# Optimization experiments

Hardware: AMD Instinct MI355X
Metric: run time of the kernel (lower is better)

## Reference

```python
"""Hybrid chunk-causal streaming-encoder layer with Hymba-style parallel head groups.

One layer = pre-RMSNorm -> single combined input projection whose columns are
partitioned between a GLA head group (gated linear attention, chunked scan) and an
MLA head group (multi-head latent attention with low-rank KV and a decoupled rotary
key, QK-norm, block-causal chunk mask) -> concatenation of both groups' head outputs
-> single output projection -> residual; then pre-RMSNorm -> squared-ReLU MLP -> residual.

Inputs:  x (BATCH, SEQ, D_MODEL) float32, positions (BATCH, SEQ) int32 (absolute stream
         positions used by the rotary key/query part), plus per-layer parameters.
Output:  (BATCH, SEQ, D_MODEL).
"""
import jax
import jax.numpy as jnp
from jax import lax

D_MODEL = 1024
BATCH = 2
SEQ = 8192
DEPTH = 1

CHUNK = 64
QBLOCK = 128
EPS = 1e-6

GLA_HEADS = 4
GLA_DK = 64
GLA_DV = 128
GLA_GATE_RANK = 16
GLA_GATE_NORMALIZER = 16.0
GLA_LOG_GATE_MIN = -1.0

MLA_HEADS = 8
MLA_Q_RANK = 256
MLA_KV_RANK = 128
MLA_NOPE = 64
MLA_ROPE = 32
MLA_V = 64
ROPE_BASE = 10000.0

GLA_QK_W = GLA_HEADS * GLA_DK
GLA_V_W = GLA_HEADS * GLA_DV
D_PROJ = 2 * GLA_QK_W + 2 * GLA_V_W + GLA_GATE_RANK + MLA_Q_RANK + MLA_KV_RANK + MLA_ROPE
D_MIX = GLA_V_W + MLA_HEADS * MLA_V

D_FF = 4 * D_MODEL


def _rmsnorm(x, g):
    xf = x.astype(jnp.float32)
    y = xf * lax.rsqrt(jnp.mean(xf * xf, axis=-1, keepdims=True) + EPS)
    return (y * g.astype(jnp.float32)).astype(x.dtype)


def _proj_split_points():
    widths = (GLA_QK_W, GLA_QK_W, GLA_V_W, GLA_GATE_RANK, GLA_V_W, MLA_Q_RANK, MLA_KV_RANK)
    pts, acc = [], 0
    for w in widths:
        acc += w
        pts.append(acc)
    return pts


def _gla_chunked(q, k, v, log_a):
    """Gated linear attention S_t = diag(a_t) S_{t-1} + k_t^T v_t, o_t = q_t S_t,
    computed chunkwise (chunk = CHUNK). q, k, log_a: (B,S,H,DK); v: (B,S,H,DV)."""
    b_, s_, h_, dk = q.shape
    dv = v.shape[-1]
    n = s_ // CHUNK

    def to_chunks(t):
        return t.astype(jnp.float32).reshape(b_, n, CHUNK, h_, t.shape[-1]).transpose(0, 3, 1, 2, 4)

    q, k, v, log_a = to_chunks(q), to_chunks(k), to_chunks(v), to_chunks(log_a)
    cum = jnp.cumsum(log_a, axis=3)
    q_dec = q * (dk ** -0.5) * jnp.exp(cum)
    k_inv = k * jnp.exp(-cum)
    causal = jnp.tril(jnp.ones((CHUNK, CHUNK), dtype=bool))
    scores = jnp.where(causal, jnp.einsum('bhncd,bhnjd->bhncj', q_dec, k_inv), 0.0)
    o_intra = jnp.einsum('bhncj,bhnjv->bhncv', scores, v)

    cum_last = cum[:, :, :, -1, :]
    k_to_end = k * jnp.exp(cum_last[:, :, :, None, :] - cum)
    chunk_kv = jnp.einsum('bhncd,bhncv->bhndv', k_to_end, v)

    def step(state, inp):
        decay, kv = inp
        return jnp.exp(decay)[..., None] * state + kv, state

    init = jnp.zeros((b_, h_, dk, dv), jnp.float32)
    _, prev = lax.scan(step, init, (jnp.moveaxis(cum_last, 2, 0), jnp.moveaxis(chunk_kv, 2, 0)))
    prev = jnp.moveaxis(prev, 0, 2)
    o = o_intra + jnp.einsum('bhncd,bhndv->bhncv', q_dec, prev)
    return o.transpose(0, 2, 3, 1, 4).reshape(b_, s_, h_, dv)


def _rope_tables(positions):
    inv_freq = ROPE_BASE ** (-jnp.arange(0, MLA_ROPE, 2, dtype=jnp.float32) / MLA_ROPE)
    ang = positions.astype(jnp.float32)[..., None] * inv_freq
    return jnp.cos(ang)[:, :, None, :], jnp.sin(ang)[:, :, None, :]


def _apply_rope(x, cos, sin):
    half = MLA_ROPE // 2
    xf = x.astype(jnp.float32)
    x1, x2 = xf[..., :half], xf[..., half:]
    return jnp.concatenate([x1 * cos - x2 * sin, x1 * sin + x2 * cos], axis=-1).astype(x.dtype)


def _chunk_causal_attention(q, k, v):
    """Softmax attention with block-causal chunk mask, swept over QBLOCK-query blocks.
    q, k: (B,S,H,DQK); v: (B,S,H,DV) -> (B,S,H*DV)."""
    b_, s_, h_, dqk = q.shape
    dv = v.shape[-1]
    nb = s_ // QBLOCK
    scale = dqk ** -0.5
    qb = q.reshape(b_, nb, QBLOCK, h_, dqk).transpose(1, 0, 3, 2, 4)
    kh = k.transpose(0, 2, 1, 3)
    vh = v.transpose(0, 2, 1, 3)
    key_chunk = jnp.arange(s_) // CHUNK

    def one_block(args):
        q_blk, blk = args
        s = jnp.einsum('bhqd,bhkd->bhqk', q_blk, kh, preferred_element_type=jnp.float32) * scale
        q_chunk = (blk * QBLOCK + jnp.arange(QBLOCK)) // CHUNK
        mask = key_chunk[None, :] <= q_chunk[:, None]
        p = jax.nn.softmax(jnp.where(mask, s, -1e30), axis=-1)
        return jnp.einsum('bhqk,bhkv->bhqv', p.astype(vh.dtype), vh)

    out = lax.map(one_block, (qb, jnp.arange(nb)))
    return out.transpose(1, 0, 3, 2, 4).reshape(b_, s_, h_ * dv)


def setup_inputs(seed: int = 0) -> dict:
    key = jax.random.key(seed)
    ks = jax.random.split(key, 20)
    f32 = jnp.float32

    def w(k, shape, fan_in):
        return jax.random.normal(k, shape, f32) * fan_in ** -0.5

    def gain(k, shape):
        return 1.0 + 0.05 * jax.random.normal(k, shape, f32)

    x = jax.random.normal(ks[0], (BATCH, SEQ, D_MODEL), f32)
    offset = jax.random.randint(ks[1], (BATCH, 1), 0, 64, dtype=jnp.int32) * CHUNK
    positions = (offset + jnp.arange(SEQ, dtype=jnp.int32)[None, :]).astype(jnp.int32)
    return {
        'x': x,
        'positions': positions,
        'attn_norm': gain(ks[2], (DEPTH, D_MODEL)),
        'w_in': w(ks[3], (DEPTH, D_MODEL, D_PROJ), D_MODEL),
        'w_gate_up': w(ks[4], (DEPTH, GLA_GATE_RANK, GLA_QK_W), GLA_GATE_RANK),
        'b_gate': 0.1 * jax.random.normal(ks[5], (DEPTH, GLA_QK_W), f32),
        'gla_out_norm': gain(ks[6], (DEPTH, GLA_DV)),
        'q_a_norm': gain(ks[7], (DEPTH, MLA_Q_RANK)),
        'w_uq': w(ks[8], (DEPTH, MLA_Q_RANK, MLA_HEADS * (MLA_NOPE + MLA_ROPE)), MLA_Q_RANK),
        'kv_a_norm': gain(ks[9], (DEPTH, MLA_KV_RANK)),
        'w_ukv': w(ks[10], (DEPTH, MLA_KV_RANK, MLA_HEADS * (MLA_NOPE + MLA_V)), MLA_KV_RANK),
        'q_head_norm': gain(ks[11], (DEPTH, MLA_NOPE + MLA_ROPE)),
        'k_head_norm': gain(ks[12], (DEPTH, MLA_NOPE + MLA_ROPE)),
        'w_out': w(ks[13], (DEPTH, D_MIX, D_MODEL), D_MIX),
        'mlp_norm': gain(ks[14], (DEPTH, D_MODEL)),
        'w_up': w(ks[15], (DEPTH, D_MODEL, D_FF), D_MODEL),
        'w_down': w(ks[16], (DEPTH, D_FF, D_MODEL), D_FF),
    }


def reference(x, positions, attn_norm, w_in, w_gate_up, b_gate, gla_out_norm, q_a_norm, w_uq,
              kv_a_norm, w_ukv, q_head_norm, k_head_norm, w_out, mlp_norm, w_up, w_down):
    b_, s_, _ = x.shape
    cos, sin = _rope_tables(positions)
    split_pts = _proj_split_points()
    for l in range(DEPTH):
        h = _rmsnorm(x, attn_norm[l])
        z = h @ w_in[l]
        zq, zk, zv, zgate, zg, zcq, zckv, zkpe = jnp.split(z, split_pts, axis=-1)

        gq = zq.reshape(b_, s_, GLA_HEADS, GLA_DK)
        gk = zk.reshape(b_, s_, GLA_HEADS, GLA_DK)
        gv = zv.reshape(b_, s_, GLA_HEADS, GLA_DV)
        gate_logit = (zgate @ w_gate_up[l] + b_gate[l]).astype(jnp.float32)
        log_a = jnp.maximum(jax.nn.log_sigmoid(gate_logit) / GLA_GATE_NORMALIZER, GLA_LOG_GATE_MIN)
        log_a = log_a.reshape(b_, s_, GLA_HEADS, GLA_DK)
        o_gla = _gla_chunked(gq, gk, gv, log_a).astype(x.dtype)
        o_gla = _rmsnorm(o_gla, gla_out_norm[l]) * jax.nn.silu(zg.reshape(b_, s_, GLA_HEADS, GLA_DV))
        o_gla = o_gla.reshape(b_, s_, GLA_V_W)

        q = (_rmsnorm(zcq, q_a_norm[l]) @ w_uq[l]).reshape(b_, s_, MLA_HEADS, MLA_NOPE + MLA_ROPE)
        kv = (_rmsnorm(zckv, kv_a_norm[l]) @ w_ukv[l]).reshape(b_, s_, MLA_HEADS, MLA_NOPE + MLA_V)
        k_nope, v = kv[..., :MLA_NOPE], kv[..., MLA_NOPE:]
        k_pe = jnp.broadcast_to(zkpe[:, :, None, :], (b_, s_, MLA_HEADS, MLA_ROPE))
        k = jnp.concatenate([k_nope, k_pe], axis=-1)
        q = _rmsnorm(q, q_head_norm[l])
        k = _rmsnorm(k, k_head_norm[l])
        q = jnp.concatenate([q[..., :MLA_NOPE], _apply_rope(q[..., MLA_NOPE:], cos, sin)], axis=-1)
        k = jnp.concatenate([k[..., :MLA_NOPE], _apply_rope(k[..., MLA_NOPE:], cos, sin)], axis=-1)
        o_mla = _chunk_causal_attention(q, k, v)

        x = x + jnp.concatenate([o_gla, o_mla], axis=-1) @ w_out[l]

        h = _rmsnorm(x, mlp_norm[l])
        x = x + jnp.square(jax.nn.relu(h @ w_up[l])) @ w_down[l]
    return x
```

## Files before the change

kernel.hip:

```cpp
#include <hip/hip_runtime.h>
#include <cstdio>
#include <cstdint>
#ifndef DUP_MASK
#define DUP_MASK 0u
#endif
#define DUPL(k) (((DUP_MASK) >> (k)) & 1u)

constexpr int BATCH = 2, SEQ = 8192, DM = 1024, M = BATCH * SEQ;
constexpr int DPROJ = 1968, NZ = 2048, DFF = 4096;
constexpr int GH = 4, GDK = 64, GDV = 128, GRANK = 16, NCH = SEQ / 64;
constexpr int MH = 8, QRANK = 256, KVRANK = 128, NOPE = 64, ROPE = 32, MV = 64, DQK = 96;
constexpr float EPS = 1e-6f;
constexpr float QSCALE = 0.10206207261596577f * 1.4426950408889634f;
constexpr int ZC_Q = 0, ZC_K = 256, ZC_V = 512, ZC_G = 1024, ZC_CQ = 1536, ZC_CKV = 1792, ZC_KPE = 1920, ZC_GATE = 1952;
__host__ __device__ __forceinline__ size_t ztile(size_t r, int c) { return ((r >> 4) * 64 + (size_t)(c >> 5)) * 512 + (r & 15) * 32 + (c & 31); }

constexpr size_t MiB = 1u << 20;
constexpr size_t WS_CTL = 0;
constexpr size_t WS_WIN = 1 * MiB, WS_WUQ = 5 * MiB, WS_WUKV = 6 * MiB, WS_WO = 7 * MiB, WS_WUP = 9 * MiB, WS_WDN = 17 * MiB;
constexpr size_t WS_SSQ = 25 * MiB, WS_DEC = 512 * 1024, WS_COS = 26 * MiB, WS_SIN = 27 * MiB;
constexpr size_t CTL_ZERO_BYTES = 64 * 1024;
constexpr size_t WS_SSQQ = 5 * MiB + 512 * 1024, WS_SSQKV = 5 * MiB + 768 * 1024, WS_SSQPE = 6 * MiB + 512 * 1024;
constexpr size_t WS_A = 28 * MiB;
constexpr size_t WS_B = 60 * MiB;
constexpr size_t WS_Z = 92 * MiB;
constexpr size_t WS_QF = 156 * MiB, WS_AQ = 156 * MiB, WS_AKV = 164 * MiB, WS_KF = 180 * MiB, WS_VF = 204 * MiB;
constexpr size_t WS_CKV = 220 * MiB;
constexpr size_t WS_H = 92 * MiB;
constexpr size_t WS_END = 252 * MiB;

typedef unsigned short bf16;
typedef float f32x4 __attribute__((ext_vector_type(4)));
typedef unsigned u32x2 __attribute__((ext_vector_type(2)));
typedef unsigned u32x4 __attribute__((ext_vector_type(4)));

__device__ __forceinline__ float bf2f(unsigned b) { return __uint_as_float(b << 16); }
__device__ __forceinline__ unsigned f2bf(float f) { unsigned u = __float_as_uint(f); return (u + 0x7fffu + ((u >> 16) & 1u)) >> 16; }
typedef float f32x2c_t __attribute__((ext_vector_type(2))); typedef __bf16 bf16x2c_t __attribute__((ext_vector_type(2)));
__device__ __forceinline__ unsigned pk2(float lo, float hi) { f32x2c_t v = {lo, hi}; bf16x2c_t b = __builtin_convertvector(v, bf16x2c_t); return __builtin_bit_cast(unsigned, b); }
__device__ __forceinline__ float wave_sum(float v) {
#pragma unroll
    for (int o = 1; o < 64; o <<= 1) v += __shfl_xor(v, o);
    return v;
}

__device__ __forceinline__ unsigned otid() { unsigned t = threadIdx.x; asm volatile("" : "+v"(t)); return t; }

struct Ctx {
    const float* x; const int* pos; const float* attn_norm; const float* w_in; const float* w_gate_up; const float* b_gate; const float* gla_out_norm;
    const float* q_a_norm; const float* w_uq; const float* kv_a_norm; const float* w_ukv; const float* q_head_norm; const float* k_head_norm;
    const float* w_out; const float* mlp_norm; const float* w_up; const float* w_down;
    float* out; unsigned char* ws;
};
constexpr int NT = 512;

__device__ __forceinline__ int win_src_col(int n) {
    if (n < 1024) return n;
    if (n < 1536) return n - 1024 + 1040;
    if (n < 1792) return n - 1536 + 1552;
    if (n < 1920) return n - 1792 + 1808;
    if (n < 1952) return n - 1920 + 1936;
    if (n < 1968) return n - 1952 + 1024;
    return -1;
}
struct MapWin { __device__ __forceinline__ int operator()(int n) const { return win_src_col(n); } };
struct MapUq  { __device__ __forceinline__ int operator()(int n) const { const int h = n >> 7, j = n & 127; return j < DQK ? h * DQK + j : -1; } };
struct MapId  { __device__ __forceinline__ int operator()(int n) const { return n; } };
template <bool GAIN, class CMap>
__device__ __forceinline__ void p0_transpose_item(const float* W, int K, int Nsrc, int N, bf16* WT, const float* kgain, float* scr, int item, int lane, const CMap& cmap) {
    const int nblk = N / 32, kb = item / nblk, nb = item % nblk, k0 = 64 * kb, n0 = 32 * nb;
    const int sc = cmap(n0 + (lane & 31)); const float keep = sc >= 0 ? 1.f : 0.f; const int scc = sc >= 0 ? sc : 0;
    const float* wp = W + (size_t)(k0 + (lane >> 5)) * Nsrc + scc;
    float v[32];
#pragma unroll
    for (int i = 0; i < 32; ++i) v[i] = wp[(size_t)(2 * i) * Nsrc];
#pragma unroll
    for (int i = 0; i < 32; ++i) { const int kk = 2 * i + (lane >> 5); float t = v[i] * keep; if (GAIN) t *= kgain[k0 + kk]; scr[kk * 33 + (lane & 31)] = t; }
    asm volatile("s_waitcnt lgkmcnt(0)" ::: "memory");
    const int c = lane & 7;
#pragma unroll
    for (int j = 0; j < 4; ++j) { const int n = (lane >> 3) + 8 * j; const float* s = scr + (8 * c) * 33 + n;
        u32x4 o; o.x = pk2(s[0 * 33], s[1 * 33]); o.y = pk2(s[2 * 33], s[3 * 33]); o.z = pk2(s[4 * 33], s[5 * 33]); o.w = pk2(s[6 * 33], s[7 * 33]);
        *(u32x4*)(WT + ((size_t)((n0 + n) >> 4) * (K >> 5) + ((k0 + 8 * c) >> 5)) * 512 + ((n0 + n) & 15) * 32 + ((k0 + 8 * c) & 31)) = o; }
    asm volatile("s_waitcnt lgkmcnt(0)" ::: "memory");
}
__device__ __forceinline__ void p0_prologue(const Ctx& C, float* lds) {
    const size_t gt = (size_t)blockIdx.x * NT + otid(), GT = (size_t)gridDim.x * NT;
    bf16* win = (bf16*)(C.ws + WS_WIN); bf16* wuq = (bf16*)(C.ws + WS_WUQ); bf16* wukv = (bf16*)(C.ws + WS_WUKV);
    bf16* wo = (bf16*)(C.ws + WS_WO); bf16* wup = (bf16*)(C.ws + WS_WUP); bf16* wdn = (bf16*)(C.ws + WS_WDN);
    {   const int lane_ = otid() & 63, wv = otid() >> 6; float* scr = lds + wv * (64 * 33 + 32);
        const int gw_ = (int)(gt >> 6), NGW_ = (int)(GT >> 6);
        constexpr int I_IN = (DM / 64) * (NZ / 32), I_UQ = (QRANK / 64) * (1024 / 32), I_UKV = (KVRANK / 64) * (1024 / 32), I_O = (DM / 64) * (DM / 32), I_UP = (DM / 64) * (DFF / 32), I_DN = (DFF / 64) * (DM / 32);
        constexpr int NITEMS = I_IN + I_UQ + I_UKV;
        (void)wo; (void)wup; (void)wdn; (void)I_O; (void)I_UP; (void)I_DN;
        for (int it = gw_; it < NITEMS; it += NGW_) {
            int r = it;
            if (r < I_IN) { p0_transpose_item<false>(C.w_in, DM, DPROJ, NZ, win, nullptr, scr, r, lane_, MapWin{}); continue; } r -= I_IN;
            if (r < I_UQ) { p0_transpose_item<true>(C.w_uq, QRANK, MH * DQK, 1024, wuq, C.q_a_norm, scr, r, lane_, MapUq{}); continue; } r -= I_UQ;
            p0_transpose_item<true>(C.w_ukv, KVRANK, 1024, 1024, wukv, C.kv_a_norm, scr, r, lane_, MapId{});
        }
    }
    const int lane = otid() & 63; const int gw = (int)(gt >> 6), NGW = (int)(GT >> 6);
    bf16* XN = (bf16*)(C.ws + WS_A); float* COS = (float*)(C.ws + WS_COS); float* SIN = (float*)(C.ws + WS_SIN);
    f32x4 gn[4];
#pragma unroll
    for (int j = 0; j < 4; ++j) gn[j] = ((const f32x4*)C.attn_norm)[lane + 64 * j];
    for (int m = gw; m < M; m += 2 * NGW) {
        const int m2 = m + NGW;
        const f32x4* xa = (const f32x4*)(C.x + (size_t)m * DM) + lane; const f32x4* xb = (const f32x4*)(C.x + (size_t)(m2 < M ? m2 : m) * DM) + lane;
        f32x4 va[4], vb[4]; float sa = 0.f, sb = 0.f;
#pragma unroll
        for (int j = 0; j < 4; ++j) { va[j] = xa[64 * j]; vb[j] = xb[64 * j]; }
#pragma unroll
        for (int j = 0; j < 4; ++j) { sa += (va[j].x * va[j].x + va[j].y * va[j].y) + (va[j].z * va[j].z + va[j].w * va[j].w); sb += (vb[j].x * vb[j].x + vb[j].y * vb[j].y) + (vb[j].z * vb[j].z + vb[j].w * vb[j].w); }
        const float ra = rsqrtf(wave_sum(sa) * (1.f / DM) + EPS), rb = rsqrtf(wave_sum(sb) * (1.f / DM) + EPS);
        u32x2* oa = (u32x2*)(XN + (size_t)m * DM) + lane; u32x2* ob = (u32x2*)(XN + (size_t)m2 * DM) + lane;
#pragma unroll
        for (int j = 0; j < 4; ++j) { u32x2 w; w.x = pk2(va[j].x * ra * gn[j].x, va[j].y * ra * gn[j].y); w.y = pk2(va[j].z * ra * gn[j].z, va[j].w * ra * gn[j].w); oa[64 * j] = w; }
        if (m2 < M) {
#pragma unroll
            for (int j = 0; j < 4; ++j) { u32x2 w; w.x = pk2(vb[j].x * rb * gn[j].x, vb[j].y * rb * gn[j].y); w.y = pk2(vb[j].z * rb * gn[j].z, vb[j].w * rb * gn[j].w); ob[64 * j] = w; } }
    }
    for (size_t i = gt; i < (size_t)M * 16; i += GT) { const int m = (int)(i >> 4), f = (int)(i & 15);
        const float invf = exp2f(-(float)(2 * f) * (1.f / 32.f) * 13.287712379549449f);
        const float ang = (float)C.pos[m] * invf; float sn, cs; sincosf(ang, &sn, &cs); COS[i] = cs; SIN[i] = sn; }
}

__device__ __forceinline__ void p0_late_weights(const Ctx& C, float* lds) {
    const unsigned t = otid(); if (t < 256) return;
    bf16* wo = (bf16*)(C.ws + WS_WO); bf16* wup = (bf16*)(C.ws + WS_WUP); bf16* wdn = (bf16*)(C.ws + WS_WDN);
    const int lane_ = t & 63, wv = (t >> 6) - 4; float* scr = lds + wv * (64 * 33 + 32);
    const int gw_ = (int)blockIdx.x * 4 + wv, NGW_ = (int)gridDim.x * 4;
    constexpr int I_O = (DM / 64) * (DM / 32), I_UP = (DM / 64) * (DFF / 32), I_DN = (DFF / 64) * (DM / 32);
    for (int it = gw_; it < I_O + I_UP + I_DN; it += NGW_) {
        int r = it;
        if (r < I_UP) { p0_transpose_item<true>(C.w_up, DM, DFF, DFF, wup, C.mlp_norm, scr, r, lane_, MapId{}); continue; } r -= I_UP;
        if (r < I_DN) { p0_transpose_item<false>(C.w_down, DFF, DM, DM, wdn, nullptr, scr, r, lane_, MapId{}); continue; } r -= I_DN;
        p0_transpose_item<false>(C.w_out, DM, DM, DM, wo, nullptr, scr, r, lane_, MapId{});
    }
}

__device__ __forceinline__ void unpack8(const u32x4 w, float (&v)[8]) { v[0] = bf2f(w.x & 0xffffu); v[1] = bf2f(w.x >> 16); v[2] = bf2f(w.y & 0xffffu); v[3] = bf2f(w.y >> 16);
    v[4] = bf2f(w.z & 0xffffu); v[5] = bf2f(w.z >> 16); v[6] = bf2f(w.w & 0xffffu); v[7] = bf2f(w.w >> 16); }
__device__ __forceinline__ u32x4 pack8(const float (&v)[8]) { u32x4 w; w.x = pk2(v[0], v[1]); w.y = pk2(v[2], v[3]); w.z = pk2(v[4], v[5]); w.w = pk2(v[6], v[7]); return w; }
constexpr float LOG2E = 1.4426950408889634f, LN2 = 0.6931471805599453f;
__device__ __forceinline__ float fexp(float x) { return __builtin_amdgcn_exp2f(x * LOG2E); }
__device__ __forceinline__ float log_gate(float gl) { const float ls = fminf(gl, 0.f) - LN2 * __builtin_amdgcn_logf(1.f + fexp(-fabsf(gl))); return fmaxf(ls * (1.f / 16.f), -1.f); }
__device__ __forceinline__ float silu_f(float g) { return g * __builtin_amdgcn_rcpf(1.f + fexp(-g)); }
__device__ __forceinline__ void gla_scan(const Ctx& C) {
    const float* CKV = (const float*)(C.ws + WS_CKV); const float* DEC = (const float*)(C.ws + WS_DEC); bf16* PREV = (bf16*)(C.ws + WS_A);
    if (otid() >= 256) return;
    for (int e = blockIdx.x * 256 + otid(); e < BATCH * GH * 128 * 64; e += gridDim.x * 256) {
        const int d = e & 63, v = (e >> 6) & 127, bh = e >> 13; float st = 0.f;
        for (int n0 = 0; n0 < NCH; n0 += 16) {
            float cv[16], dv[16];
#pragma unroll
            for (int i = 0; i < 16; ++i) { const size_t u = (size_t)bh * NCH + n0 + i; cv[i] = CKV[(u * 128 + v) * 64 + d]; dv[i] = DEC[u * 64 + d]; }
#pragma unroll
            for (int i = 0; i < 16; ++i) { const size_t u = (size_t)bh * NCH + n0 + i; PREV[(u * 128 + v) * 64 + d] = (bf16)f2bf(st); st = dv[i] * st + cv[i]; }
        }
    }
}

namespace att {
typedef short bf16x8 __attribute__((ext_vector_type(8)));
typedef short s16x4 __attribute__((ext_vector_type(4)));
typedef float f32x16 __attribute__((ext_vector_type(16)));
typedef __attribute__((address_space(3))) const char* lds_cptr;
constexpr int KSLOT = 12288, VSLOT = 8192, LDS_K = 0, LDS_V = 3 * KSLOT, LDS_WS = LDS_V + 3 * VSLOT, LDS_OST = LDS_WS + 8 * 256, LDS_TOTAL = LDS_OST + 8 * 4096;
constexpr int QP = MH * DQK, VP = MH * MV;
#define ATT_SBAR() __builtin_amdgcn_sched_barrier(0)
__device__ __forceinline__ int crow(int r, int hi) { return (r & 3) + 8 * (r >> 2) + 4 * hi; }
__device__ __forceinline__ void glds16(const void* gsrc, unsigned lds_dst) { unsigned keep;
    asm volatile("s_mov_b32 %0, m0\n\ts_mov_b32 m0, %2\n\ts_nop 0\n\tglobal_load_lds_dwordx4 %1, off\n\ts_mov_b32 m0, %0" : "=&s"(keep) : "v"(gsrc), "s"(lds_dst) : "memory"); }
typedef float f32x2_t __attribute__((ext_vector_type(2))); typedef __bf16 bf16x2_t __attribute__((ext_vector_type(2)));
__device__ __forceinline__ unsigned cvtpk_s(float lo, float hi) { f32x2_t v = {lo, hi}; bf16x2_t b = __builtin_convertvector(v, bf16x2_t); return __builtin_bit_cast(unsigned, b); }
typedef short att_v4i16 __attribute__((ext_vector_type(4)));
__device__ __forceinline__ s16x4 vtr(lds_cptr p) { return __builtin_bit_cast(s16x4, __builtin_amdgcn_ds_read_tr16_b64_v4i16((__attribute__((address_space(3))) att_v4i16*)p)); }
#define ATT_MX3(a, b, c) __builtin_fmaxf(__builtin_fmaxf((a), (b)), (c))
__device__ __forceinline__ float rowmax(const f32x16& p0, const f32x16& p1) {
    float a = ATT_MX3(p0[0], p0[1], p1[0]), b = ATT_MX3(p0[2], p0[3], p1[1]); a = ATT_MX3(a, p1[2], p1[3]);
#pragma unroll
    for (int r = 4; r < 16; r += 4) { a = ATT_MX3(a, p0[r], p0[r + 1]); b = ATT_MX3(b, p0[r + 2], p0[r + 3]); a = ATT_MX3(a, p1[r], p1[r + 1]); b = ATT_MX3(b, p1[r + 2], p1[r + 3]); }
    float m = __builtin_fmaxf(a, b); auto rr = __builtin_amdgcn_permlane32_swap(__float_as_uint(m), __float_as_uint(m), false, false);
    return __builtin_fmaxf(__uint_as_float(rr[0]), __uint_as_float(rr[1])); }
__device__ __forceinline__ void pv(f32x16* o, int vb, bf16x8 pa0, bf16x8 pa1, bf16x8 pa2, bf16x8 pa3) {
#pragma unroll
    for (int d0 = 0; d0 < 2; ++d0) { s16x4 lo[4], hi[4];
#pragma unroll
        for (int ks = 0; ks < 4; ++ks) {
            asm volatile("ds_read_b64_tr_b16 %0,%1 offset:%c2" : "=&v"(lo[ks]) : "v"(vb), "i"(d0 * 4096 + ks * 1024) : "memory");
            asm volatile("ds_read_b64_tr_b16 %0,%1 offset:%c2" : "=&v"(hi[ks]) : "v"(vb), "i"(d0 * 4096 + ks * 1024 + 512) : "memory"); }
        asm volatile("s_waitcnt lgkmcnt(0)" ::: "memory"); ATT_SBAR();
#define ATT_PK(k) (bf16x8){lo[k][0], lo[k][1], lo[k][2], lo[k][3], hi[k][0], hi[k][1], hi[k][2], hi[k][3]}
        o[d0] = __builtin_amdgcn_mfma_f32_32x32x16_bf16(pa0, ATT_PK(0), o[d0], 0, 0, 0);
        o[d0] = __builtin_amdgcn_mfma_f32_32x32x16_bf16(pa1, ATT_PK(1), o[d0], 0, 0, 0);
        o[d0] = __builtin_amdgcn_mfma_f32_32x32x16_bf16(pa2, ATT_PK(2), o[d0], 0, 0, 0);
        o[d0] = __builtin_amdgcn_mfma_f32_32x32x16_bf16(pa3, ATT_PK(3), o[d0], 0, 0, 0);
#undef ATT_PK
    }
}
#define ATT_WAIT_BAR0() asm volatile("s_waitcnt vmcnt(0) lgkmcnt(0)\n\ts_barrier" ::: "memory")
template <int THRL, bool NOMAX>
__device__ __forceinline__ void attn_unit(int b, int h, int qb, const bf16* Q, const bf16* K, const bf16* V, bf16* O, char* shm) {
    const int tid = threadIdx.x, lane = tid & 63, r32 = lane & 31, hi = lane >> 5; const int wid = __builtin_amdgcn_readfirstlane(tid >> 6);
    const long rowbase = (long)b * SEQ; const int q0 = qb * 256; const int NTL = 4 * qb + 4, tmax = 4 * qb + (wid >> 1);
    const bf16* Qw = Q + (rowbase + q0 + wid * 32) * QP + h * DQK;
    const long bh = (long)b * MH + h;
    const bf16* ksrc0 = K + (bh * 128 * 12 + wid) * 512 + lane * 8;
    const bf16* ksrc1 = K + (bh * 128 * 12 + 8 + (wid & 3)) * 512 + lane * 8;
    const bf16* vsrc = V + (bh * 128 * 2 + (wid >> 2)) * 2048 + (16 * (wid & 3) + (lane >> 2)) * 32 + (lane & 3) * 8;
    const unsigned lds0 = (unsigned)(uintptr_t)shm;
    const unsigned kdst0 = lds0 + LDS_K + wid * 1024, kdst1 = lds0 + LDS_K + (8 + (wid & 3)) * 1024, vdst = lds0 + LDS_V + wid * 1024;
    float* wsf = (float*)(shm + LDS_WS) + wid * 64;
#define ATT_DMA(t, s) do { glds16(ksrc0 + (long)(t) * 6144, (unsigned)__builtin_amdgcn_readfirstlane(kdst0 + (s) * KSLOT)); \
        if (wid < 4) glds16(ksrc1 + (long)(t) * 6144, (unsigned)__builtin_amdgcn_readfirstlane(kdst1 + (s) * KSLOT)); \
        glds16(vsrc + (long)(t) * 4096, (unsigned)__builtin_amdgcn_readfirstlane(vdst + (s) * VSLOT)); } while (0)
    ATT_DMA(0, 0);
    bf16x8 qr[6];
#pragma unroll
    for (int d0 = 0; d0 < 6; ++d0) qr[d0] = *reinterpret_cast<const bf16x8*>(&Qw[(long)r32 * QP + d0 * 16 + hi * 8]);
    asm volatile("" :: "v"(qr[0]), "v"(qr[1]), "v"(qr[2]), "v"(qr[3]), "v"(qr[4]), "v"(qr[5]));
    float mhat = 0.f, l_reg = 0.f; f32x16 o[2]; o[0] = f32x16{}; o[1] = f32x16{}; f32x16 negm = f32x16{}; if constexpr (!NOMAX) asm volatile("" : "+v"(negm));
    const lds_cptr shm3 = (lds_cptr)shm;
    const int vlane = ((lane >> 4) & 1) * 32 + (lane & 3) * 8 + (4 * hi + ((lane & 15) >> 2)) * 64;
    u32x4 pw0 = (u32x4){0u, 0u, 0u, 0u}, pw1 = pw0, pw2 = pw0, pw3 = pw0;
    s16x4 vlo[8], vhi[8]; f32x16 p0 = f32x16{}, p1 = f32x16{};
#define ATT_KRD(slot, d0) do { ka[slot] = *(const __attribute__((address_space(3))) bf16x8*)(kp + (d0) * 2048); kb[slot] = *(const __attribute__((address_space(3))) bf16x8*)(kp + (d0) * 2048 + 512); } while (0)
#define ATT_VRD(i) do { vlo[i] = vtr(vp + (((i) >> 2) * 4096 + ((i) & 3) * 1024)); vhi[i] = vtr(vp + (((i) >> 2) * 4096 + ((i) & 3) * 1024 + 512)); } while (0)
#define ATT_QK(s) do { \
        const lds_cptr kp = shm3 + LDS_K + (s) * KSLOT + hi * 1024 + r32 * 16; const lds_cptr vp = shm3 + LDS_V + (s) * VSLOT + vlane; \
        bf16x8 ka[3], kb[3]; \
        ATT_KRD(0, 0); ATT_KRD(1, 1); ATT_SBAR(); \
        ATT_KRD(2, 2); p0 = __builtin_amdgcn_mfma_f32_32x32x16_bf16(ka[0], qr[0], negm, 0, 0, 0); p1 = __builtin_amdgcn_mfma_f32_32x32x16_bf16(kb[0], qr[0], negm, 0, 0, 0); ATT_VRD(0); ATT_VRD(1); ATT_SBAR(); \
        ATT_KRD(0, 3); p0 = __builtin_amdgcn_mfma_f32_32x32x16_bf16(ka[1], qr[1], p0, 0, 0, 0); p1 = __builtin_amdgcn_mfma_f32_32x32x16_bf16(kb[1], qr[1], p1, 0, 0, 0); ATT_VRD(2); ATT_VRD(3); ATT_SBAR(); \
        ATT_KRD(1, 4); p0 = __builtin_amdgcn_mfma_f32_32x32x16_bf16(ka[2], qr[2], p0, 0, 0, 0); p1 = __builtin_amdgcn_mfma_f32_32x32x16_bf16(kb[2], qr[2], p1, 0, 0, 0); ATT_VRD(4); ATT_VRD(5); ATT_SBAR(); \
        ATT_KRD(2, 5); p0 = __builtin_amdgcn_mfma_f32_32x32x16_bf16(ka[0], qr[3], p0, 0, 0, 0); p1 = __builtin_amdgcn_mfma_f32_32x32x16_bf16(kb[0], qr[3], p1, 0, 0, 0); ATT_VRD(6); ATT_VRD(7); ATT_SBAR(); \
        p0 = __builtin_amdgcn_mfma_f32_32x32x16_bf16(ka[1], qr[4], p0, 0, 0, 0); p1 = __builtin_amdgcn_mfma_f32_32x32x16_bf16(kb[1], qr[4], p1, 0, 0, 0); ATT_SBAR(); \
        p0 = __builtin_amdgcn_mfma_f32_32x32x16_bf16(ka[2], qr[5], p0, 0, 0, 0); p1 = __builtin_amdgcn_mfma_f32_32x32x16_bf16(kb[2], qr[5], p1, 0, 0, 0); ATT_SBAR(); \
    } while (0)
#define ATT_SM(t) do { \
        if constexpr (!NOMAX) { const float rm = rowmax(p0, p1); \
        if ((t) == 0) { mhat = rm; \
            _Pragma("unroll") for (int r = 0; r < 16; ++r) { p0[r] -= rm; p1[r] -= rm; } \
            _Pragma("unroll") for (int r = 0; r < 16; ++r) negm[r] = -mhat; \
            asm volatile("" : "+v"(negm)); \
        } else if (__any(rm > (float)THRL)) { const float dl = __builtin_fmaxf(rm, 0.f); mhat += dl; \
            _Pragma("unroll") for (int r = 0; r < 16; ++r) { p0[r] -= dl; p1[r] -= dl; } \
            _Pragma("unroll") for (int r = 0; r < 16; ++r) negm[r] = -mhat; \
            asm volatile("" : "+v"(negm)); \
            const float f = __builtin_amdgcn_exp2f(-dl); l_reg *= f; if (hi == 0) wsf[r32] = f; \
            asm volatile("s_waitcnt lgkmcnt(0)" ::: "memory"); \
            _Pragma("unroll") for (int d_ = 0; d_ < 2; ++d_) _Pragma("unroll") for (int r = 0; r < 16; ++r) o[d_][r] *= wsf[crow(r, hi)]; } } \
        float sa0, sa1, sa2, sa3;        \
        p0[0] = __builtin_amdgcn_exp2f(p0[0]); p1[0] = __builtin_amdgcn_exp2f(p1[0]); p0[1] = __builtin_amdgcn_exp2f(p0[1]); p1[1] = __builtin_amdgcn_exp2f(p1[1]); \
        _Pragma("unroll") for (int r = 2; r < 16; r += 2) { p0[r] = __builtin_amdgcn_exp2f(p0[r]); p1[r] = __builtin_amdgcn_exp2f(p1[r]); p0[r + 1] = __builtin_amdgcn_exp2f(p0[r + 1]); p1[r + 1] = __builtin_amdgcn_exp2f(p1[r + 1]); \
            if (r == 2) { asm("v_add_f32 %0, %1, %2" : "=v"(sa0) : "v"(p0[0]), "v"(p0[2])); asm("v_add_f32 %0, %1, %2" : "=v"(sa1) : "v"(p1[0]), "v"(p1[2])); asm("v_add_f32 %0, %1, %2" : "=v"(sa2) : "v"(p0[1]), "v"(p0[3])); asm("v_add_f32 %0, %1, %2" : "=v"(sa3) : "v"(p1[1]), "v"(p1[3])); } \
            else { asm("v_add_f32 %0, %0, %1" : "+v"(sa0) : "v"(p0[r])); asm("v_add_f32 %0, %0, %1" : "+v"(sa1) : "v"(p1[r])); asm("v_add_f32 %0, %0, %1" : "+v"(sa2) : "v"(p0[r + 1])); asm("v_add_f32 %0, %0, %1" : "+v"(sa3) : "v"(p1[r + 1])); } } \
        l_reg += (sa0 + sa1) + (sa2 + sa3); \
        pw0 = (u32x4){cvtpk_s(p0[0], p0[1]), cvtpk_s(p0[2], p0[3]), cvtpk_s(p0[4], p0[5]), cvtpk_s(p0[6], p0[7])}; \
        pw1 = (u32x4){cvtpk_s(p0[8], p0[9]), cvtpk_s(p0[10], p0[11]), cvtpk_s(p0[12], p0[13]), cvtpk_s(p0[14], p0[15])}; \
        pw2 = (u32x4){cvtpk_s(p1[0], p1[1]), cvtpk_s(p1[2], p1[3]), cvtpk_s(p1[4], p1[5]), cvtpk_s(p1[6], p1[7])}; \
        pw3 = (u32x4){cvtpk_s(p1[8], p1[9]), cvtpk_s(p1[10], p1[11]), cvtpk_s(p1[12], p1[13]), cvtpk_s(p1[14], p1[15])}; \
    } while (0)
#define ATT_VFR(i) (bf16x8){vlo[i][0], vlo[i][1], vlo[i][2], vlo[i][3], vhi[i][0], vhi[i][1], vhi[i][2], vhi[i][3]}
#define ATT_PV(s) do { ATT_SBAR(); \
        o[0] = __builtin_amdgcn_mfma_f32_32x32x16_bf16(__builtin_bit_cast(bf16x8, pw0), ATT_VFR(0), o[0], 0, 0, 0); o[1] = __builtin_amdgcn_mfma_f32_32x32x16_bf16(__builtin_bit_cast(bf16x8, pw0), ATT_VFR(4), o[1], 0, 0, 0); \
        o[0] = __builtin_amdgcn_mfma_f32_32x32x16_bf16(__builtin_bit_cast(bf16x8, pw1), ATT_VFR(1), o[0], 0, 0, 0); o[1] = __builtin_amdgcn_mfma_f32_32x32x16_bf16(__builtin_bit_cast(bf16x8, pw1), ATT_VFR(5), o[1], 0, 0, 0); \
        o[0] = __builtin_amdgcn_mfma_f32_32x32x16_bf16(__builtin_bit_cast(bf16x8, pw2), ATT_VFR(2), o[0], 0, 0, 0); o[1] = __builtin_amdgcn_mfma_f32_32x32x16_bf16(__builtin_bit_cast(bf16x8, pw2), ATT_VFR(6), o[1], 0, 0, 0); \
        o[0] = __builtin_amdgcn_mfma_f32_32x32x16_bf16(__builtin_bit_cast(bf16x8, pw3), ATT_VFR(3), o[0], 0, 0, 0); o[1] = __builtin_amdgcn_mfma_f32_32x32x16_bf16(__builtin_bit_cast(bf16x8, pw3), ATT_VFR(7), o[1], 0, 0, 0); \
    } while (0)
    int s_cur = 0, s_prev = 2;
    if (wid < 4) __builtin_amdgcn_s_setprio(1);
    if (wid < 4) {
        for (int t = 0; t < NTL; ++t) {
            ATT_WAIT_BAR0();
            const int s_next = (s_cur == 2) ? 0 : s_cur + 1;
            if (t + 1 < NTL) ATT_DMA(t + 1, s_next);
            if (t >= 1 && t - 1 <= tmax) { ATT_SM(t - 1); ATT_PV(s_prev); }
            if (t <= tmax) ATT_QK(s_cur);
            asm volatile("" : "+v"(o[0]), "+v"(o[1]), "+v"(p0), "+v"(p1));
            s_prev = s_cur; s_cur = s_next;
        }
        if (NTL - 1 <= tmax) { ATT_SM(NTL - 1); ATT_PV(s_prev); }
    } else {
        for (int t = 0; t < NTL; ++t) {
            ATT_WAIT_BAR0();
            const int s_next = (s_cur == 2) ? 0 : s_cur + 1;
            if (t + 1 < NTL) ATT_DMA(t + 1, s_next);
            if (t >= 1 && t - 1 <= tmax) ATT_PV(s_prev);
            if (t <= tmax) { ATT_QK(s_cur); ATT_SM(t); }
            asm volatile("" : "+v"(o[0]), "+v"(o[1]));
            s_prev = s_cur; s_cur = s_next;
        }
        if (NTL - 1 <= tmax) ATT_PV(s_prev);
    }
    __builtin_amdgcn_s_setprio(0);
    { auto rr = __builtin_amdgcn_permlane32_swap(__float_as_uint(l_reg), __float_as_uint(l_reg), false, false); l_reg = __uint_as_float(rr[0]) + __uint_as_float(rr[1]); }
    if (hi == 0) wsf[32 + r32] = l_reg;
    asm volatile("s_waitcnt lgkmcnt(0)" ::: "memory");
    float rli[16];
#pragma unroll
    for (int r = 0; r < 16; ++r) rli[r] = __builtin_amdgcn_rcpf(wsf[32 + crow(r, hi)]);
    const long orow0 = rowbase + q0 + wid * 32; const int ocol0 = 512 + h * MV;
    { bf16* stg = (bf16*)(shm + LDS_OST) + wid * 2048;
#pragma unroll
        for (int r = 0; r < 16; ++r) { const int orow = crow(r, hi);
#pragma unroll
            for (int d0 = 0; d0 < 2; ++d0) stg[orow * 64 + d0 * 32 + r32] = (bf16)f2bf(o[d0][r] * rli[r]); }
        asm volatile("s_waitcnt lgkmcnt(0)" ::: "memory");
#pragma unroll
        for (int i = 0; i < 4; ++i) { const int row = i * 8 + (lane >> 3), ch = lane & 7; const u32x4 v = *(const u32x4*)(stg + row * 64 + ch * 8); const long r = orow0 + row; const int c = ocol0 + ch * 8;
            *(u32x4*)(O + ((r >> 4) * 32 + (c >> 5)) * 512 + (r & 15) * 32 + (c & 31)) = v; } }
    asm volatile("s_waitcnt lgkmcnt(0)\n\ts_barrier" ::: "memory");
#undef ATT_DMA
#undef ATT_QK
#undef ATT_SM
#undef ATT_KRD
#undef ATT_VRD
#undef ATT_VFR
#undef ATT_PV
}
__device__ __forceinline__ void attn_phase(const Ctx& C, char* lds) {
    const bf16* QF = (const bf16*)(C.ws + WS_QF); const bf16* KF = (const bf16*)(C.ws + WS_KF); const bf16* VF = (const bf16*)(C.ws + WS_VF); bf16* O = (bf16*)(C.ws + WS_B);
    const int G = (int)gridDim.x, bx = (int)blockIdx.x; const int vcu = (G % 8 == 0) ? (bx % 8) * (G / 8) + bx / 8 : bx;
    float gq = 0.f, gk = 0.f;
    for (int i = (int)(threadIdx.x & 63); i < DQK; i += 64) { gq = __builtin_fmaxf(gq, __builtin_fabsf(C.q_head_norm[i])); gk = __builtin_fmaxf(gk, __builtin_fabsf(C.k_head_norm[i])); }
#pragma unroll
    for (int o = 32; o >= 1; o >>= 1) { gq = __builtin_fmaxf(gq, __shfl_xor(gq, o)); gk = __builtin_fmaxf(gk, __shfl_xor(gk, o)); }
    const float sbound = 9.7980f * 1.4427f * 1.02f * gq * gk;
    const bool nomax = __builtin_amdgcn_readfirstlane((int)(sbound < 64.f)) != 0;
    for (int i = vcu; i < BATCH * MH * 32; i += G) { const int bh = (i & 255) >> 4, s = i & 15, qb = (i < 256) ? 31 - s : s;
        if (nomax) attn_unit<8, true>(bh >> 3, bh & 7, qb, QF, KF, VF, O, lds); else attn_unit<8, false>(bh >> 3, bh & 7, qb, QF, KF, VF, O, lds); }
    __syncthreads();
}
}

namespace gla {
using att::bf16x8; using att::s16x4; using att::f32x16; using att::lds_cptr; using att::crow; using att::cvtpk_s;
constexpr int L_VIMG = 0, L_QIMG = 16384, L_KIMG = 24576, L_WT = 32768, L_OBUF = 36864, OLD = 132, L_WG = 73728, L_BG = L_WG + 16384;
#define GLA_BAR() asm volatile("s_waitcnt lgkmcnt(0)\n\ts_barrier" ::: "memory")
__device__ __forceinline__ void stage_gate(const Ctx& C, unsigned char* lds) {
    const int tid = threadIdx.x;
#pragma unroll
    for (int i = 0; i < 2; ++i) *(f32x4*)(lds + L_WG + (tid + NT * i) * 16) = *(const f32x4*)(C.w_gate_up + (tid + NT * i) * 4);
    if (tid < 64) *(f32x4*)(lds + L_BG + tid * 16) = *(const f32x4*)(C.b_gate + tid * 4);
}
__device__ __forceinline__ void cum_rows(const u32x4 g0, const u32x4 g1, int h, const unsigned char* lds, float (&cum)[8], float (&tot)[8]) {
    const int tid = threadIdx.x, lane = tid & 63; const int wv = __builtin_amdgcn_readfirstlane(tid >> 6);
    float zg[16];
    { float a[8], b[8]; unpack8(g0, a); unpack8(g1, b);
#pragma unroll
      for (int j = 0; j < 8; ++j) { zg[j] = a[j]; zg[8 + j] = b[j]; } }
    float x[8];
    { const f32x4 b0 = *(const f32x4*)(lds + L_BG + (h * 64 + 8 * wv) * 4), b1 = *(const f32x4*)(lds + L_BG + (h * 64 + 8 * wv + 4) * 4);
      x[0] = b0.x; x[1] = b0.y; x[2] = b0.z; x[3] = b0.w; x[4] = b1.x; x[5] = b1.y; x[6] = b1.z; x[7] = b1.w; }
#pragma unroll
    for (int gh = 0; gh < 2; ++gh) { f32x4 w0[8], w1[8];
#pragma unroll
        for (int g = 0; g < 8; ++g) { w0[g] = *(const f32x4*)(lds + L_WG + ((gh * 8 + g) * 256 + h * 64 + 8 * wv) * 4); w1[g] = *(const f32x4*)(lds + L_WG + ((gh * 8 + g) * 256 + h * 64 + 8 * wv + 4) * 4); }
#pragma unroll
        for (int g = 0; g < 8; ++g) { const float z = zg[gh * 8 + g];
            x[0] += z * w0[g].x; x[1] += z * w0[g].y; x[2] += z * w0[g].z; x[3] += z * w0[g].w; x[4] += z * w1[g].x; x[5] += z * w1[g].y; x[6] += z * w1[g].z; x[7] += z * w1[g].w; } }
#pragma unroll
    for (int j = 0; j < 8; ++j) x[j] = log_gate(x[j]);
#define GLA_DPP(v, ctrl, rmask) __builtin_bit_cast(float, __builtin_amdgcn_update_dpp(0, __builtin_bit_cast(int, (v)), (ctrl), (rmask), 0xF, true))
#pragma unroll
    for (int j = 0; j < 8; ++j) { float v = x[j];
        v += GLA_DPP(v, 0x111, 0xF); v += GLA_DPP(v, 0x112, 0xF); v += GLA_DPP(v, 0x114, 0xF); v += GLA_DPP(v, 0x118, 0xF);
        v += GLA_DPP(v, 0x142, 0xA); v += GLA_DPP(v, 0x143, 0xC);
        cum[j] = v; tot[j] = __builtin_bit_cast(float, __builtin_amdgcn_readlane(__builtin_bit_cast(int, v), 63)); }
#undef GLA_DPP
}
__device__ __forceinline__ void trfrag4(int base, bf16x8 (&f)[4]) {
    s16x4 lo[4], hi[4];
#pragma unroll
    for (int ks = 0; ks < 4; ++ks) {
        asm volatile("ds_read_b64_tr_b16 %0,%1 offset:%c2" : "=&v"(lo[ks]) : "v"(base), "i"(ks * 1024) : "memory");
        asm volatile("ds_read_b64_tr_b16 %0,%1 offset:%c2" : "=&v"(hi[ks]) : "v"(base), "i"(ks * 1024 + 512) : "memory"); }
    asm volatile("s_waitcnt lgkmcnt(0)" ::: "memory"); __builtin_amdgcn_sched_barrier(0);
#pragma unroll
    for (int ks = 0; ks < 4; ++ks) f[ks] = (bf16x8){lo[ks][0], lo[ks][1], lo[ks][2], lo[ks][3], hi[ks][0], hi[ks][1], hi[ks][2], hi[ks][3]};
}
struct Raw { u32x4 q, k, v0, v1, g0, g1, z0, z1; bf16x8 pf[4]; };
template <bool P2>
__device__ __forceinline__ void load_raw(const Ctx& C, int u, Raw& R) {
    const bf16* Z = (const bf16*)(C.ws + WS_Z); const bf16* PREV = (const bf16*)(C.ws + WS_A);
    const int tid = threadIdx.x, lane = tid & 63, r32 = lane & 31, hi = lane >> 5, c = tid >> 3, dc = tid & 7; const int wv = __builtin_amdgcn_readfirstlane(tid >> 6);
    const int n = u % NCH, h = (u / NCH) % GH, b = u / (NCH * GH); const int row0 = b * SEQ + n * 64;
    const size_t rl_ = (size_t)(row0 + lane);
    R.k = *(const u32x4*)(Z + ztile(rl_, ZC_K + h * 64 + 8 * wv)); R.g0 = *(const u32x4*)(Z + ztile(rl_, ZC_GATE)); R.g1 = *(const u32x4*)(Z + ztile(rl_, ZC_GATE + 8));
    { const int j = tid >> 4, cc = tid & 15; R.v0 = *(const u32x4*)(Z + ztile((size_t)(row0 + j), ZC_V + h * 128 + cc * 8)); R.v1 = *(const u32x4*)(Z + ztile((size_t)(row0 + 32 + j), ZC_V + h * 128 + cc * 8)); }
    if (P2) { R.q = *(const u32x4*)(Z + ztile(rl_, ZC_Q + h * 64 + 8 * wv)); const size_t rc_ = (size_t)(row0 + c); R.z0 = *(const u32x4*)(Z + ztile(rc_, ZC_G + h * 128 + 16 * dc)); R.z1 = *(const u32x4*)(Z + ztile(rc_, ZC_G + h * 128 + 16 * dc + 8));
        const int cb = wv & 3;
#pragma unroll
        for (int s = 0; s < 4; ++s) R.pf[s] = *(const bf16x8*)(PREV + ((size_t)u * 128 + 32 * cb + r32) * 64 + 16 * s + 8 * hi); }
}
__device__ __forceinline__ void store_vimg(const Raw& R, unsigned char* lds) {
    const int tid = threadIdx.x, j = tid >> 4, cc = tid & 15;
    *(u32x4*)(lds + L_VIMG + (cc >> 2) * 4096 + j * 64 + (cc & 3) * 16) = R.v0; *(u32x4*)(lds + L_VIMG + (cc >> 2) * 4096 + (32 + j) * 64 + (cc & 3) * 16) = R.v1;
}
__device__ __forceinline__ void pass1(const Ctx& C, unsigned char* lds) {
    float* CKV = (float*)(C.ws + WS_CKV); float* DEC = (float*)(C.ws + WS_DEC);
    const int tid = threadIdx.x, lane = tid & 63, r32 = lane & 31, hi = lane >> 5, c = tid >> 3, dc = tid & 7; const int wv = __builtin_amdgcn_readfirstlane(tid >> 6);
    const unsigned lds0 = (unsigned)(uintptr_t)lds; const int lpart = ((lane >> 4) & 1) * 32 + (lane & 3) * 8 + (4 * hi + ((lane & 15) >> 2)) * 64;
    const int NU = BATCH * GH * NCH, G = (int)gridDim.x;
    __syncthreads(); stage_gate(C, lds);
    Raw cur; if ((int)blockIdx.x < NU) load_raw<false>(C, (int)blockIdx.x, cur);
    for (int u = blockIdx.x; u < NU; u += G) {
        const int h = (u / NCH) % GH;
        Raw nxt = cur; if (u + G < NU) load_raw<false>(C, u + G, nxt);
        GLA_BAR();
        store_vimg(cur, lds);
        float kv[8]; unpack8(cur.k, kv);
        float cum[8], tot[8]; cum_rows(cur.g0, cur.g1, h, lds, cum, tot);
#pragma unroll
        for (int j = 0; j < 8; ++j) kv[j] *= fexp(tot[j] - cum[j]);
        *(u32x4*)(lds + L_QIMG + (wv >> 2) * 4096 + lane * 64 + (wv & 3) * 16) = pack8(kv);
        if (lane == 63) {
#pragma unroll
            for (int j = 0; j < 8; ++j) DEC[(size_t)u * 64 + 8 * wv + j] = fexp(tot[j]); }
        GLA_BAR();
        const int vb = wv >> 1, db = wv & 1;
        bf16x8 af[4], bfr[4]; trfrag4((int)(lds0 + L_VIMG + vb * 4096) + lpart, af); trfrag4((int)(lds0 + L_QIMG + db * 4096) + lpart, bfr);
        f32x16 o = f32x16{};
#pragma unroll
        for (int ks = 0; ks < 4; ++ks) o = __builtin_amdgcn_mfma_f32_32x32x16_bf16(af[ks], bfr[ks], o, 0, 0, 0);
#pragma unroll
        for (int r = 0; r < 16; ++r) CKV[((size_t)u * 128 + 32 * vb + crow(r, hi)) * 64 + 32 * db + r32] = o[r];
        cur = nxt;
    }
    __syncthreads();
}
__device__ __forceinline__ void pass2(const Ctx& C, unsigned char* lds) {
    bf16* MIX = (bf16*)(C.ws + WS_B);
    const int tid = threadIdx.x, lane = tid & 63, r32 = lane & 31, hi = lane >> 5, c = tid >> 3, dc = tid & 7; const int wv = __builtin_amdgcn_readfirstlane(tid >> 6);
    const unsigned lds0 = (unsigned)(uintptr_t)lds; const int lpart = ((lane >> 4) & 1) * 32 + (lane & 3) * 8 + (4 * hi + ((lane & 15) >> 2)) * 64;
    const lds_cptr L3 = (lds_cptr)lds; float* obuf = (float*)(lds + L_OBUF);
    const int rb = wv >> 2, cb = wv & 3;
    const int NU = BATCH * GH * NCH, G = (int)gridDim.x;
    f32x4 gn[4];
#pragma unroll
    for (int i = 0; i < 4; ++i) gn[i] = *(const f32x4*)(C.gla_out_norm + 16 * dc + 4 * i);
    __syncthreads(); stage_gate(C, lds);
    Raw cur; if ((int)blockIdx.x < NU) load_raw<true>(C, (int)blockIdx.x, cur);
    for (int u = blockIdx.x; u < NU; u += G) {
        const int n = u % NCH, h = (u / NCH) % GH, b = u / (NCH * GH); const int row0 = b * SEQ + n * 64;
        Raw nxt = cur; if (u + G < NU) load_raw<true>(C, u + G, nxt);
        GLA_BAR();
        store_vimg(cur, lds);
        float qv[8], kv[8]; unpack8(cur.q, qv); unpack8(cur.k, kv);
        float cum[8], tot[8]; cum_rows(cur.g0, cur.g1, h, lds, cum, tot);
#pragma unroll
        for (int j = 0; j < 8; ++j) { qv[j] *= 0.125f * fexp(cum[j]); kv[j] *= fexp(-cum[j]); }
        *(u32x4*)(lds + L_QIMG + wv * 1024 + lane * 16) = pack8(qv); *(u32x4*)(lds + L_KIMG + wv * 1024 + lane * 16) = pack8(kv);
        GLA_BAR();
        bf16x8 qr[4];
#pragma unroll
        for (int s = 0; s < 4; ++s) qr[s] = *(const __attribute__((address_space(3))) bf16x8*)(L3 + L_QIMG + (2 * s + hi) * 1024 + (32 * rb + r32) * 16);
        f32x16 p0 = f32x16{}, p1 = f32x16{};
#pragma unroll
        for (int s = 0; s < 4; ++s) { const lds_cptr kp = L3 + L_KIMG + (2 * s + hi) * 1024 + r32 * 16;
            const bf16x8 a0 = *(const __attribute__((address_space(3))) bf16x8*)(kp), a1 = *(const __attribute__((address_space(3))) bf16x8*)(kp + 512);
            p0 = __builtin_amdgcn_mfma_f32_32x32x16_bf16(a0, qr[s], p0, 0, 0, 0); p1 = __builtin_amdgcn_mfma_f32_32x32x16_bf16(a1, qr[s], p1, 0, 0, 0); }
        const int cq = 32 * rb + r32;
#pragma unroll
        for (int r = 0; r < 16; ++r) { const int j = crow(r, hi); p0[r] = (j <= cq) ? p0[r] : 0.f; p1[r] = (j + 32 <= cq) ? p1[r] : 0.f; }
        u32x4 pw0, pw1, pw2, pw3;
        pw0 = (u32x4){cvtpk_s(p0[0], p0[1]), cvtpk_s(p0[2], p0[3]), cvtpk_s(p0[4], p0[5]), cvtpk_s(p0[6], p0[7])};
        pw1 = (u32x4){cvtpk_s(p0[8], p0[9]), cvtpk_s(p0[10], p0[11]), cvtpk_s(p0[12], p0[13]), cvtpk_s(p0[14], p0[15])};
        pw2 = (u32x4){cvtpk_s(p1[0], p1[1]), cvtpk_s(p1[2], p1[3]), cvtpk_s(p1[4], p1[5]), cvtpk_s(p1[6], p1[7])};
        pw3 = (u32x4){cvtpk_s(p1[8], p1[9]), cvtpk_s(p1[10], p1[11]), cvtpk_s(p1[12], p1[13]), cvtpk_s(p1[14], p1[15])};
        __builtin_amdgcn_sched_barrier(0);
        bf16x8 vf[4]; trfrag4((int)(lds0 + L_VIMG + cb * 4096) + lpart, vf);
        f32x16 o = f32x16{};
        o = __builtin_amdgcn_mfma_f32_32x32x16_bf16(__builtin_bit_cast(bf16x8, pw0), vf[0], o, 0, 0, 0);
        o = __builtin_amdgcn_mfma_f32_32x32x16_bf16(__builtin_bit_cast(bf16x8, pw1), vf[1], o, 0, 0, 0);
        o = __builtin_amdgcn_mfma_f32_32x32x16_bf16(__builtin_bit_cast(bf16x8, pw2), vf[2], o, 0, 0, 0);
        o = __builtin_amdgcn_mfma_f32_32x32x16_bf16(__builtin_bit_cast(bf16x8, pw3), vf[3], o, 0, 0, 0);
#pragma unroll
        for (int s = 0; s < 4; ++s) o = __builtin_amdgcn_mfma_f32_32x32x16_bf16(qr[s], cur.pf[s], o, 0, 0, 0);
#pragma unroll
        for (int r = 0; r < 16; ++r) obuf[(32 * rb + crow(r, hi)) * OLD + 32 * cb + r32] = o[r];
        GLA_BAR();
        { float ov[16];
#pragma unroll
            for (int i = 0; i < 4; ++i) { const f32x4 t = *(const f32x4*)(obuf + c * OLD + 16 * dc + 4 * i); ov[4 * i] = t.x; ov[4 * i + 1] = t.y; ov[4 * i + 2] = t.z; ov[4 * i + 3] = t.w; }
            float ss = 0.f;
#pragma unroll
            for (int i = 0; i < 16; ++i) ss += ov[i] * ov[i];
            ss += __shfl_xor(ss, 1); ss += __shfl_xor(ss, 2); ss += __shfl_xor(ss, 4);
            const float rn = rsqrtf(ss * (1.f / GDV) + EPS); const size_t row = (size_t)(row0 + c);
            float g0[8], g1[8]; unpack8(cur.z0, g0); unpack8(cur.z1, g1);
            const float gv[16] = {gn[0].x, gn[0].y, gn[0].z, gn[0].w, gn[1].x, gn[1].y, gn[1].z, gn[1].w, gn[2].x, gn[2].y, gn[2].z, gn[2].w, gn[3].x, gn[3].y, gn[3].z, gn[3].w};
            float w0[8], w1[8];
#pragma unroll
            for (int i = 0; i < 8; ++i) { w0[i] = ov[i] * rn * gv[i] * silu_f(g0[i]); w1[i] = ov[8 + i] * rn * gv[8 + i] * silu_f(g1[i]); }
            { const int c0 = h * 128 + 16 * dc; bf16* mp = MIX + ((row >> 4) * 32 + (c0 >> 5)) * 512 + (row & 15) * 32 + (c0 & 31);
              *(u32x4*)mp = pack8(w0); *(u32x4*)(mp + 8) = pack8(w1); } }
        cur = nxt;
    }
    __syncthreads();
}
#undef GLA_BAR
}

namespace pg8 {
#define PG8_LAS __attribute__((address_space(3)))
typedef unsigned short bf16_t;
typedef short bf16x8 __attribute__((ext_vector_type(8)));
typedef float f32x4 __attribute__((ext_vector_type(4)));
typedef unsigned u32x4 __attribute__((ext_vector_type(4)));
constexpr int BM = 256, BK = 64, HALF = 128, HTB = HALF * BK * 2  , STAGE_BYTES = 8 * HTB, NXCD = 8, WGM = 8;

__host__ __device__ __forceinline__ int lds_byte(int r, int c) { const int st = (r >> 4) * 2 + (c >> 5), rr = r & 15, cc = c & 31, ob = rr * 64 + cc * 2; return st * 1024 + (ob ^ (((ob >> 9) & 1) << 5)); }
__host__ __device__ __forceinline__ void stage_rc(int b, int& R, int& C) { const int st = b / 1024, sb = b % 1024, swz = sb ^ (((sb >> 9) & 1) << 5); R = (st >> 1) * 16 + swz / 64; C = (st & 1) * 32 + (swz % 64) / 2; }
__host__ __device__ __forceinline__ int perm32(int rho) { const int n = rho >> 4, i = rho & 15; return 8 * (i >> 2) + 4 * n + (i & 3); }

struct Unit { int pm, pn; };
struct Gemm { const bf16_t* A; const bf16_t* Bt; int M, N, K, lda; bool ta, tb; };

struct StaticOrder {
    int nM, nN, nwg, G, c;
    __host__ __device__ void init(int M, int N, int G_, int c_) { nM = M / BM; nN = N / BM; nwg = nM * nN; G = G_; c = c_; }
    __host__ __device__ bool next(int i, Unit& u) const {
        const long L = (long)i * G + c; if (L >= nwg) return false;
        int wgid = (int)L; { const int q = nwg / NXCD, r = nwg % NXCD, xcd = wgid % NXCD, off = wgid / NXCD; wgid = (xcd < r ? xcd * (q + 1) : r * (q + 1) + (xcd - r) * q) + off; }
        const int nig = WGM * nN, gid = wgid / nig, fm = gid * WGM, gsz = (nM - fm) < WGM ? (nM - fm) : WGM;
        u.pm = fm + ((wgid % nig) % gsz); u.pn = (wgid % nig) / gsz; return true;
    }
    __device__ __forceinline__ void a_ready(const Unit&) const {}
    __device__ __forceinline__ void done(const Unit&) const {}
};

__device__ __forceinline__ unsigned cvt_pk_bf16(float lo, float hi) { unsigned r; asm volatile("v_cvt_pk_bf16_f32 %0, %1, %2" : "=v"(r) : "v"(lo), "v"(hi)); return r; }
typedef float f32x2 __attribute__((ext_vector_type(2)));
__device__ __forceinline__ void st16_wt(void* p, u32x4 v) { asm volatile("global_store_dwordx4 %0, %1, off sc1\n\ts_nop 1" :: "v"(p), "v"(v) : "memory"); }
typedef unsigned u32x2v __attribute__((ext_vector_type(2)));
struct EpiBf16 {
    static constexpr bool PERM = true, AFTER_DRAIN = false; static constexpr int PROBE_BIT = 26;
    bf16_t* O; int ldc;
    __device__ __forceinline__ void operator()(const f32x4 (&acc)[2][2][4][2], const Unit& u, int wr, int wc, int fr, int fq) const {
        const int row0 = u.pm * BM + wr * 64 + fr, col0 = u.pn * BM + wc * 32 + 8 * fq;
#pragma unroll
        for (int ai = 0; ai < 2; ++ai)
#pragma unroll
            for (int m = 0; m < 4; ++m) { bf16_t* rowp = O + (size_t)(row0 + ai * HALF + m * 16) * ldc + col0;
#pragma unroll
                for (int bj = 0; bj < 2; ++bj) { const f32x4 v0 = acc[ai][bj][m][0], v1 = acc[ai][bj][m][1];
                    u32x4 w; w.x = cvt_pk_bf16(v0[0], v0[1]); w.y = cvt_pk_bf16(v0[2], v0[3]); w.z = cvt_pk_bf16(v1[0], v1[1]); w.w = cvt_pk_bf16(v1[2], v1[3]);
                    *(u32x4*)(rowp + bj * HALF) = w; } }
    }
};
struct EpiZ {
    static constexpr bool PERM = true, AFTER_DRAIN = false; static constexpr int PROBE_BIT = 27;
    bf16_t* O; int ldc; float* ssqq; float* ssqkv; float* ssqpe;
    __device__ __forceinline__ void operator()(const f32x4 (&acc)[2][2][4][2], const Unit& u, int wr, int wc, int fr, int fq) const {
        const int row0 = u.pm * BM + wr * 64 + fr, col0 = u.pn * BM + wc * 32 + 8 * fq;
#pragma unroll
        for (int ai = 0; ai < 2; ++ai)
#pragma unroll
            for (int m = 0; m < 4; ++m) { const int r = row0 + ai * HALF + m * 16; bf16_t* rowp = O + ((size_t)(r >> 4) * (ldc >> 5) + (col0 >> 5)) * 512 + (r & 15) * 32 + (col0 & 31); float sq[2];
#pragma unroll
                for (int bj = 0; bj < 2; ++bj) { const f32x4 v0 = acc[ai][bj][m][0], v1 = acc[ai][bj][m][1];
                    u32x4 w; w.x = cvt_pk_bf16(v0[0], v0[1]); w.y = cvt_pk_bf16(v0[2], v0[3]); w.z = cvt_pk_bf16(v1[0], v1[1]); w.w = cvt_pk_bf16(v1[2], v1[3]);
                    st16_wt(rowp + bj * 4 * 512, w);
                    sq[bj] = ((v0[0] * v0[0] + v0[1] * v0[1]) + (v0[2] * v0[2] + v0[3] * v0[3])) + ((v1[0] * v1[0] + v1[1] * v1[1]) + (v1[2] * v1[2] + v1[3] * v1[3])); }
                if (u.pn == 6) { float s = sq[0] + sq[1]; s += __shfl_xor(s, 16); s += __shfl_xor(s, 32); if (fq == 0) ssqq[(size_t)r * 4 + wc] = s; }
                else if (u.pn == 7) { float s = sq[0]; s += __shfl_xor(s, 16); s += __shfl_xor(s, 32); if (fq == 0) ssqkv[(size_t)r * 4 + wc] = s;
                    if (wc == 0) { float t = sq[1]; t += __shfl_xor(t, 16); t += __shfl_xor(t, 32); if (fq == 0) ssqpe[r] = t; } } }
    }
};
struct EpiQ {
    static constexpr bool PERM = false, AFTER_DRAIN = true; static constexpr int PROBE_BIT = 25;
    const float* ssqq; const float* gq; const float* cosT; const float* sinT; bf16_t* QF; float eps, qscale;
    __device__ __forceinline__ void fused(f32x4 (&acc)[2][2][4][2], const Unit& u, int wr, int wc, int fr, int fq, PG8_LAS unsigned char* lds, int wid, int lane) const {
        PG8_LAS float* P = (PG8_LAS float*)lds;
        f32x4 s4A[2][4];
#pragma unroll
        for (int ai = 0; ai < 2; ++ai)
#pragma unroll
            for (int m = 0; m < 4; ++m) s4A[ai][m] = *(const f32x4*)(ssqq + (size_t)(u.pm * BM + ai * HALF + wr * 64 + m * 16 + fr) * 4);
        __builtin_amdgcn_sched_barrier(0);
#pragma unroll
        for (int ai = 0; ai < 2; ++ai)
#pragma unroll
            for (int m = 0; m < 4; ++m) { const int rl = ai * HALF + wr * 64 + m * 16 + fr; const f32x4 s4 = s4A[ai][m];
                const float ra = __builtin_amdgcn_rsqf(((s4[0] + s4[1]) + (s4[2] + s4[3])) * (1.0f / 256.0f) + eps);
#pragma unroll
                for (int bj = 0; bj < 2; ++bj) { float s = 0.f;
#pragma unroll
                    for (int n = 0; n < 2; ++n) { const f32x4 v = acc[ai][bj][m][n] * ra; acc[ai][bj][m][n] = v; s += (v[0] * v[0] + v[1] * v[1]) + (v[2] * v[2] + v[3] * v[3]); }
                    s += __shfl_xor(s, 16); s += __shfl_xor(s, 32);
                    if (fq == 0) P[(rl * 2 + bj) * 4 + wc] = s; } }
        asm volatile("s_waitcnt lgkmcnt(0)" ::: "memory"); __builtin_amdgcn_s_barrier(); asm volatile("" ::: "memory");
        PG8_LAS unsigned char* ST = lds + 8192;
        if (wc < 3) {
            const int j0 = wc * 32 + 4 * fq; const f32x4 g0 = *(const f32x4*)(gq + j0), g1 = *(const f32x4*)(gq + j0 + 16);
            f32x4 csA[2][4], snA[2][4];
#pragma unroll
            for (int ai = 0; ai < 2; ++ai)
#pragma unroll
                for (int m = 0; m < 4; ++m) { const size_t r = (size_t)(u.pm * BM + ai * HALF + wr * 64 + m * 16 + fr); csA[ai][m] = (f32x4){1.f, 1.f, 1.f, 1.f}; snA[ai][m] = (f32x4){0.f, 0.f, 0.f, 0.f};
                    if (wc == 2) { csA[ai][m] = *(const f32x4*)(cosT + r * 16 + 4 * fq); snA[ai][m] = *(const f32x4*)(sinT + r * 16 + 4 * fq); } }
            __builtin_amdgcn_sched_barrier(0);
#pragma unroll
            for (int ai = 0; ai < 2; ++ai)
#pragma unroll
                for (int m = 0; m < 4; ++m) { const int rl = ai * HALF + wr * 64 + m * 16 + fr; const f32x4 cs = csA[ai][m], sn = snA[ai][m];
#pragma unroll
                    for (int bj = 0; bj < 2; ++bj) { const f32x4 p = *(const PG8_LAS f32x4*)(P + (rl * 2 + bj) * 4);
                        const float rh = qscale * __builtin_amdgcn_rsqf(((p[0] + p[1]) + (p[2] + p[3])) * (1.0f / 96.0f) + eps);
                        const f32x4 a = acc[ai][bj][m][0] * rh * g0, b = acc[ai][bj][m][1] * rh * g1;
                        f32x4 o0 = a, o1 = b; if (wc == 2) { o0 = a * cs - b * sn; o1 = a * sn + b * cs; }
                        PG8_LAS unsigned char* dst = ST + rl * 400 + (bj * 96 + j0) * 2;
                        u32x2v w0, w1; w0.x = cvt_pk_bf16(o0[0], o0[1]); w0.y = cvt_pk_bf16(o0[2], o0[3]); w1.x = cvt_pk_bf16(o1[0], o1[1]); w1.y = cvt_pk_bf16(o1[2], o1[3]);
                        *(PG8_LAS u32x2v*)dst = w0; *(PG8_LAS u32x2v*)(dst + 32) = w1; }
                    }
        }
        asm volatile("s_waitcnt lgkmcnt(0)" ::: "memory"); __builtin_amdgcn_s_barrier(); asm volatile("" ::: "memory");
        { const int tid = wid * 64 + lane;
#pragma unroll
            for (int i = 0; i < 12; ++i) { const int idx = tid + 512 * i, row = idx / 24, ch = idx - row * 24;
                st16_wt(QF + (size_t)(u.pm * BM + row) * 768 + (2 * u.pn) * 96 + ch * 8, *(const PG8_LAS u32x4*)(ST + row * 400 + ch * 16)); } }
    }
};
struct EpiKV {
    static constexpr bool PERM = false, AFTER_DRAIN = true; static constexpr int PROBE_BIT = 24;
    const float* ssqkv; const float* ssqpe; const float* gk; const float* cosT; const float* sinT; const bf16_t* Z; bf16_t* KF; bf16_t* VF; float eps;
    __device__ __forceinline__ void fused(f32x4 (&acc)[2][2][4][2], const Unit& u, int wr, int wc, int fr, int fq, PG8_LAS unsigned char* lds, int wid, int lane) const {
        PG8_LAS float* P = (PG8_LAS float*)lds;
        f32x4 s4A[2][4];
#pragma unroll
        for (int ai = 0; ai < 2; ++ai)
#pragma unroll
            for (int m = 0; m < 4; ++m) s4A[ai][m] = *(const f32x4*)(ssqkv + (size_t)(u.pm * BM + ai * HALF + wr * 64 + m * 16 + fr) * 4);
        __builtin_amdgcn_sched_barrier(0);
#pragma unroll
        for (int ai = 0; ai < 2; ++ai)
#pragma unroll
            for (int m = 0; m < 4; ++m) { const int rl = ai * HALF + wr * 64 + m * 16 + fr; const f32x4 s4 = s4A[ai][m];
                const float ra = __builtin_amdgcn_rsqf(((s4[0] + s4[1]) + (s4[2] + s4[3])) * (1.0f / 128.0f) + eps);
#pragma unroll
                for (int bj = 0; bj < 2; ++bj) { float s = 0.f;
#pragma unroll
                    for (int n = 0; n < 2; ++n) { const f32x4 v = acc[ai][bj][m][n] * ra; acc[ai][bj][m][n] = v; s += (v[0] * v[0] + v[1] * v[1]) + (v[2] * v[2] + v[3] * v[3]); }
                    if (wc < 2) { s += __shfl_xor(s, 16); s += __shfl_xor(s, 32); if (fq == 0) P[(rl * 2 + bj) * 2 + wc] = s; } } }
        asm volatile("s_waitcnt lgkmcnt(0)" ::: "memory"); __builtin_amdgcn_s_barrier(); asm volatile("" ::: "memory");
        const int j0 = wc * 32 + 4 * fq;
        PG8_LAS unsigned char* ST = lds + 8192;
        if (wc < 2) {
            const f32x4 g0 = *(const f32x4*)(gk + j0), g1 = *(const f32x4*)(gk + j0 + 16);
            float pesA[2][4];
#pragma unroll
            for (int ai = 0; ai < 2; ++ai)
#pragma unroll
                for (int m = 0; m < 4; ++m) pesA[ai][m] = ssqpe[(size_t)(u.pm * BM + ai * HALF + wr * 64 + m * 16 + fr)];
            __builtin_amdgcn_sched_barrier(0);
#pragma unroll
            for (int ai = 0; ai < 2; ++ai)
#pragma unroll
                for (int m = 0; m < 4; ++m) { const int rl = ai * HALF + wr * 64 + m * 16 + fr; const float pes = pesA[ai][m];
#pragma unroll
                    for (int bj = 0; bj < 2; ++bj) { const float rk = __builtin_amdgcn_rsqf((P[(rl * 2 + bj) * 2] + P[(rl * 2 + bj) * 2 + 1] + pes) * (1.0f / 96.0f) + eps);
                        const f32x4 o0 = acc[ai][bj][m][0] * rk * g0, o1 = acc[ai][bj][m][1] * rk * g1; PG8_LAS unsigned char* dst = ST + rl * 400 + (bj * 96 + j0) * 2;
                        u32x2v w0, w1; w0.x = cvt_pk_bf16(o0[0], o0[1]); w0.y = cvt_pk_bf16(o0[2], o0[3]); w1.x = cvt_pk_bf16(o1[0], o1[1]); w1.y = cvt_pk_bf16(o1[2], o1[3]);
                        *(PG8_LAS u32x2v*)dst = w0; *(PG8_LAS u32x2v*)(dst + 32) = w1; }
                    asm volatile("" ::: "memory"); }
        } else {
#pragma unroll
            for (int ai = 0; ai < 2; ++ai)
#pragma unroll
                for (int m = 0; m < 4; ++m) { const int rl = ai * HALF + wr * 64 + m * 16 + fr; const size_t r = (size_t)(u.pm * BM + rl);
#pragma unroll
                    for (int bj = 0; bj < 2; ++bj) { const f32x4 o0 = acc[ai][bj][m][0], o1 = acc[ai][bj][m][1];
                        bf16_t* dst = VF + (((((size_t)(u.pm >> 5) * 8 + 2 * u.pn + bj) * 128 + (u.pm & 31) * 4 + (rl >> 6)) * 2 + (wc - 2)) * 64 + (rl & 63)) * 32 + 4 * fq;
                        u32x2v w0, w1; w0.x = cvt_pk_bf16(o0[0], o0[1]); w0.y = cvt_pk_bf16(o0[2], o0[3]); w1.x = cvt_pk_bf16(o1[0], o1[1]); w1.y = cvt_pk_bf16(o1[2], o1[3]);
                        *(u32x2v*)dst = w0; *(u32x2v*)(dst + 16) = w1; }
                    asm volatile("" ::: "memory"); }
            if (wc == 2) {
                const f32x4 g0 = *(const f32x4*)(gk + 64 + 4 * fq), g1 = *(const f32x4*)(gk + 80 + 4 * fq);
#pragma unroll
                for (int ai = 0; ai < 2; ++ai) {
                    float pesB[4]; u32x2v xaB[4], xbB[4]; f32x4 csB[4], snB[4];
#pragma unroll
                    for (int m = 0; m < 4; ++m) { const size_t r = (size_t)(u.pm * BM + ai * HALF + wr * 64 + m * 16 + fr); pesB[m] = ssqpe[r];
                        xaB[m] = *(const u32x2v*)(Z + ((r >> 4) * 64 + 60) * 512 + (r & 15) * 32 + 4 * fq); xbB[m] = *(const u32x2v*)(Z + ((r >> 4) * 64 + 60) * 512 + (r & 15) * 32 + 16 + 4 * fq);
                        csB[m] = *(const f32x4*)(cosT + r * 16 + 4 * fq); snB[m] = *(const f32x4*)(sinT + r * 16 + 4 * fq); }
                    __builtin_amdgcn_sched_barrier(0);
#pragma unroll
                    for (int m = 0; m < 4; ++m) { const int rl = ai * HALF + wr * 64 + m * 16 + fr; const float pes = pesB[m];
                        const u32x2v xa = xaB[m], xb = xbB[m];
                        const f32x4 x1 = (f32x4){__uint_as_float(xa.x << 16), __uint_as_float(xa.x & 0xffff0000u), __uint_as_float(xa.y << 16), __uint_as_float(xa.y & 0xffff0000u)};
                        const f32x4 x2 = (f32x4){__uint_as_float(xb.x << 16), __uint_as_float(xb.x & 0xffff0000u), __uint_as_float(xb.y << 16), __uint_as_float(xb.y & 0xffff0000u)};
                        const f32x4 cs = csB[m], sn = snB[m];
#pragma unroll
                        for (int bj = 0; bj < 2; ++bj) { const float rk = __builtin_amdgcn_rsqf((P[(rl * 2 + bj) * 2] + P[(rl * 2 + bj) * 2 + 1] + pes) * (1.0f / 96.0f) + eps);
                            const f32x4 a = x1 * rk * g0, b = x2 * rk * g1, o0 = a * cs - b * sn, o1 = a * sn + b * cs; PG8_LAS unsigned char* dst = ST + rl * 400 + (bj * 96 + 64 + 4 * fq) * 2;
                            u32x2v w0, w1; w0.x = cvt_pk_bf16(o0[0], o0[1]); w0.y = cvt_pk_bf16(o0[2], o0[3]); w1.x = cvt_pk_bf16(o1[0], o1[1]); w1.y = cvt_pk_bf16(o1[2], o1[3]);
                            *(PG8_LAS u32x2v*)dst = w0; *(PG8_LAS u32x2v*)(dst + 32) = w1; } }
                    asm volatile("" ::: "memory"); }
            }
        }
        asm volatile("s_waitcnt lgkmcnt(0)" ::: "memory"); __builtin_amdgcn_s_barrier(); asm volatile("" ::: "memory");
        { const int tid = wid * 64 + lane;
#pragma unroll
            for (int i = 0; i < 12; ++i) { const int idx = tid + 512 * i, ch = idx >> 8, row = idx & 255, hd = 2 * u.pn + (ch >= 12 ? 1 : 0), c = ch >= 12 ? ch - 12 : ch;
                st16_wt(KF + (((((size_t)(u.pm >> 5) * 8 + hd) * 128 + (u.pm & 31) * 4 + (row >> 6)) * 12 + c) * 64 + (row & 63)) * 8, *(const PG8_LAS u32x4*)(ST + row * 400 + ch * 16)); } }
    }
};
struct EpiOutProjG {
    static constexpr bool PERM = false, AFTER_DRAIN = false; static constexpr int PROBE_BIT = 28;
    const float* x; float* x1; bf16_t* x1b; float* ssq;
    __device__ __forceinline__ void operator()(const f32x4 (&acc)[2][2][4][2], const Unit& u, int wr, int wc, int fr, int fq) const {
        const int col0 = u.pn * BM + wc * 32 + 4 * fq;
#pragma unroll
        for (int ai = 0; ai < 2; ++ai) {
            f32x4 xr[4][2][2];
#pragma unroll
            for (int m = 0; m < 4; ++m) { const size_t off = (size_t)(u.pm * BM + ai * HALF + wr * 64 + m * 16 + fr) * 1024 + col0;
#pragma unroll
                for (int bj = 0; bj < 2; ++bj)
#pragma unroll
                    for (int n = 0; n < 2; ++n) xr[m][bj][n] = *(const f32x4*)(x + off + bj * HALF + n * 16); }
            __builtin_amdgcn_sched_barrier(0);
#pragma unroll
            for (int m = 0; m < 4; ++m) { const int r = u.pm * BM + ai * HALF + wr * 64 + m * 16 + fr; const size_t off = (size_t)r * 1024 + col0; float s = 0.f;
#pragma unroll
                for (int bj = 0; bj < 2; ++bj)
#pragma unroll
                    for (int n = 0; n < 2; ++n) { const f32x4 t = xr[m][bj][n] + acc[ai][bj][m][n];
                        u32x2v w; w.x = cvt_pk_bf16(t[0], t[1]); w.y = cvt_pk_bf16(t[2], t[3]);
                        *(u32x2v*)(x1b + ((size_t)(r >> 4) * 32 + ((col0 >> 5) + 4 * bj)) * 512 + (r & 15) * 32 + (col0 & 31) + 16 * n) = w;
                        s += (t[0] * t[0] + t[1] * t[1]) + (t[2] * t[2] + t[3] * t[3]); }
                s += __shfl_xor(s, 16); s += __shfl_xor(s, 32);
                if (fq == 0) ssq[(size_t)r * 16 + u.pn * 4 + wc] = s; }
            asm volatile("" ::: "memory"); }
    }
};
struct EpiUpG {
    static constexpr bool PERM = true, AFTER_DRAIN = false; static constexpr int PROBE_BIT = 29;
    const PG8_LAS float* rtab; bf16_t* H;
    __device__ __forceinline__ void operator()(const f32x4 (&acc)[2][2][4][2], const Unit& u, int wr, int wc, int fr, int fq) const { (*this)(acc, u, wr, wc, fr, fq, 0); }
    __device__ __forceinline__ void operator()(const f32x4 (&acc)[2][2][4][2], const Unit& u, int wr, int wc, int fr, int fq, int ui) const {
        const int row0 = u.pm * BM + wr * 64 + fr, col0 = u.pn * BM + wc * 32 + 8 * fq;
#pragma unroll
        for (int ai = 0; ai < 2; ++ai)
#pragma unroll
            for (int m = 0; m < 4; ++m) { const int r = row0 + ai * HALF + m * 16;
                const float rstd = rtab[(ui & 3) * 256 + wr * 64 + fr + ai * HALF + m * 16];
                bf16_t* rowp = H + ((size_t)(r >> 4) * 128 + (col0 >> 5)) * 512 + (r & 15) * 32 + (col0 & 31);
#pragma unroll
                for (int bj = 0; bj < 2; ++bj) { f32x4 v0 = acc[ai][bj][m][0] * rstd, v1 = acc[ai][bj][m][1] * rstd;
#pragma unroll
                    for (int e = 0; e < 4; ++e) { v0[e] = __builtin_fmaxf(v0[e], 0.f); v1[e] = __builtin_fmaxf(v1[e], 0.f); }
                    v0 = v0 * v0; v1 = v1 * v1;
                    u32x4 w; w.x = cvt_pk_bf16(v0[0], v0[1]); w.y = cvt_pk_bf16(v0[2], v0[3]); w.z = cvt_pk_bf16(v1[0], v1[1]); w.w = cvt_pk_bf16(v1[2], v1[3]);
                    st16_wt(rowp + bj * 4 * 512, w); } }
    }
};
struct EpiDownG {
    static constexpr bool PERM = false, AFTER_DRAIN = false; static constexpr int PROBE_BIT = 30;
    const bf16_t* x1b; float* out;
    __device__ __forceinline__ void operator()(const f32x4 (&acc)[2][2][4][2], const Unit& u, int wr, int wc, int fr, int fq) const {
        const int col0 = u.pn * BM + wc * 32 + 4 * fq;
        u32x2v xw[2][4][2][2];
#pragma unroll
        for (int ai = 0; ai < 2; ++ai)
#pragma unroll
            for (int m = 0; m < 4; ++m) { const size_t off = (size_t)(u.pm * BM + ai * HALF + wr * 64 + m * 16 + fr) * 1024 + col0;
#pragma unroll
                for (int bj = 0; bj < 2; ++bj)
#pragma unroll
                    for (int n = 0; n < 2; ++n) { const int r_ = u.pm * BM + ai * HALF + wr * 64 + m * 16 + fr; xw[ai][m][bj][n] = *(const u32x2v*)(x1b + ((size_t)(r_ >> 4) * 32 + ((col0 >> 5) + 4 * bj)) * 512 + (r_ & 15) * 32 + (col0 & 31) + 16 * n); } }
        __builtin_amdgcn_sched_barrier(0);
#pragma unroll
        for (int ai = 0; ai < 2; ++ai)
#pragma unroll
            for (int m = 0; m < 4; ++m) { const size_t off = (size_t)(u.pm * BM + ai * HALF + wr * 64 + m * 16 + fr) * 1024 + col0;
#pragma unroll
                for (int bj = 0; bj < 2; ++bj)
#pragma unroll
                    for (int n = 0; n < 2; ++n) { const u32x2v w = xw[ai][m][bj][n];
                        const f32x4 xr = (f32x4){__uint_as_float(w.x << 16), __uint_as_float(w.x & 0xffff0000u), __uint_as_float(w.y << 16), __uint_as_float(w.y & 0xffff0000u)};
                        *(f32x4*)(out + off + bj * HALF + n * 16) = xr + acc[ai][bj][m][n]; } }
    }
};
template <class Epi, class Sched, bool ALIGN_EPI = false, bool SP2 = false>
__device__ __forceinline__ void gemm_phase(PG8_LAS unsigned char* lds, const Gemm g, const Sched& S, const Epi& E) {
    const int tid = threadIdx.x, wid = __builtin_amdgcn_readfirstlane(tid >> 6), lane = tid & 63, wr = wid >> 2, wc = wid & 3, fr = lane & 15, fq = lane >> 4;
    const int K = g.K, nt = K / BK;
    unsigned voffA[2], voffB[2];
#pragma unroll
    for (int i = 0; i < 2; ++i) { int R, C; stage_rc(tid * 16 + i * 8192, R, C); const int Rb = Epi::PERM ? ((R & ~31) + perm32(R & 31)) : R;
        voffA[i] = g.ta ? (unsigned)(((R >> 4) * (g.lda >> 5) + (C >> 5)) * 1024 + (R & 15) * 64 + (C & 31) * 2) : (unsigned)(R * g.lda + C) * 2u;
        voffB[i] = g.tb ? (unsigned)(((Rb >> 4) * (K >> 5) + (C >> 5)) * 1024 + (Rb & 15) * 64 + (C & 31) * 2) : (unsigned)(Rb * K + C) * 2u; }
    const size_t kstepA = g.ta ? (size_t)2048 : (size_t)(BK * 2), kstepB = g.tb ? (size_t)2048 : (size_t)(BK * 2);
    const size_t hstepB = (size_t)HALF * K * 2, hstepA = (size_t)HALF * g.lda * 2;
    const size_t tstepB = 2 * hstepB, tstepA = 2 * hstepA;
    const unsigned ldsw = (unsigned)wid * 1024u;
    const int aoff = lds_byte(wr * 64 + fr, fq * 8), boff = lds_byte(wc * 32 + fr, fq * 8);
#define PG8_SA(b, h) (((b) * 2 + (h)) * HTB)
#define PG8_SB(b, h) ((4 + (b) * 2 + (h)) * HTB)
#define PG8_STAGE(bufoff, gbase, voff) do { _Pragma("unroll") for (int _i = 0; _i < 2; ++_i) \
        __builtin_amdgcn_global_load_lds((const unsigned*)((const char*)(gbase) + (voff)[_i]), (PG8_LAS unsigned*)(lds + (bufoff) + ldsw + _i * 8192), 16, 0, 0); } while (0)
#define PG8_LDA(dst, b, h) do { _Pragma("unroll") for (int m = 0; m < 4; ++m) _Pragma("unroll") for (int k = 0; k < 2; ++k) dst[m][k] = *(const PG8_LAS bf16x8*)(lds + PG8_SA(b, h) + aoff + m * 2048 + k * 1024); } while (0)
#define PG8_LDB(dst, b, h) do { _Pragma("unroll") for (int n = 0; n < 2; ++n) _Pragma("unroll") for (int k = 0; k < 2; ++k) dst[n][k] = *(const PG8_LAS bf16x8*)(lds + PG8_SB(b, h) + boff + n * 2048 + k * 1024); } while (0)
#define PG8_MMA(ai, bj, At, Bt) do { __builtin_amdgcn_s_setprio(1); _Pragma("unroll") for (int m = 0; m < 4; ++m) _Pragma("unroll") for (int n = 0; n < 2; ++n) _Pragma("unroll") for (int k = 0; k < 2; ++k) \
        acc[ai][bj][m][n] = __builtin_amdgcn_mfma_f32_16x16x32_bf16(Bt[n][k], At[m][k], acc[ai][bj][m][n], 0, 0, 0); __builtin_amdgcn_s_setprio(0); } while (0)
#define PG8_WAIT_V(n) asm volatile("s_waitcnt vmcnt(" #n ")" ::: "memory")
#define PG8_WAIT_L(n) asm volatile("s_waitcnt lgkmcnt(" #n ")" ::: "memory")
#define PG8_BAR __builtin_amdgcn_s_barrier()
#define PG8_SCHED __builtin_amdgcn_sched_barrier(0)
    Unit cur, nxt; int ui = 0;
    if (!S.next(0, cur)) return;
    f32x4 acc[2][2][4][2];
#pragma unroll
    for (int a = 0; a < 2; ++a)
#pragma unroll
        for (int b = 0; b < 2; ++b)
#pragma unroll
            for (int m = 0; m < 4; ++m)
#pragma unroll
                for (int n = 0; n < 2; ++n) acc[a][b][m][n] = (f32x4){0.f, 0.f, 0.f, 0.f};
    bf16x8 At[4][2], B0[2][2], B1[2][2];
    const char* cA = (const char*)g.A + (size_t)cur.pm * tstepA; const char* cB = (const char*)g.Bt + (size_t)cur.pn * tstepB;
    S.a_ready(cur);
    if constexpr (SP2) {
        PG8_STAGE(PG8_SB(0, 0), cB, voffB); PG8_STAGE(PG8_SB(0, 1), cB + hstepB, voffB); PG8_STAGE(PG8_SA(0, 0), cA, voffA); PG8_STAGE(PG8_SA(0, 1), cA + hstepA, voffA);
        if (wr == 1) PG8_BAR;
        PG8_WAIT_V(2); PG8_BAR;
        PG8_STAGE(PG8_SB(1, 0), cB + kstepB, voffB); PG8_STAGE(PG8_SA(1, 0), cA + kstepA, voffA); PG8_STAGE(PG8_SB(1, 1), cB + hstepB + kstepB, voffB);
        PG8_WAIT_V(6); PG8_BAR;
    } else {
        PG8_STAGE(PG8_SB(0, 0), cB, voffB); PG8_STAGE(PG8_SA(0, 0), cA, voffA); PG8_STAGE(PG8_SB(0, 1), cB + hstepB, voffB); PG8_STAGE(PG8_SA(0, 1), cA + hstepA, voffA);
        if (wr == 1) PG8_BAR;
        PG8_WAIT_V(4); PG8_BAR;
        PG8_STAGE(PG8_SB(1, 0), cB + kstepB, voffB); PG8_STAGE(PG8_SA(1, 0), cA + kstepA, voffA); PG8_STAGE(PG8_SB(1, 1), cB + hstepB + kstepB, voffB);
        PG8_WAIT_V(6); PG8_BAR;
    }
    for (;;) {
        const bool has_next = S.next(ui + 1, nxt);
        const char* nA = has_next ? (const char*)g.A + (size_t)nxt.pm * tstepA : cA; const char* nB = has_next ? (const char*)g.Bt + (size_t)nxt.pn * tstepB : cB;
        for (int t = 0; t < nt; t += 2) {
            const bool last = (t == nt - 2);
            const char* a1 = cA + (size_t)(t + 1) * kstepA;
            const char* a2 = last ? nA : cA + (size_t)(t + 2) * kstepA; const char* b2 = last ? nB : cB + (size_t)(t + 2) * kstepB;
            const char* a3 = a2 + kstepA; const char* b3 = b2 + kstepB;
            if (last && has_next) S.a_ready(nxt);
            if constexpr (SP2) {
            PG8_LDB(B0, 0, 0); PG8_LDB(B1, 0, 1); PG8_SCHED; PG8_LDA(At, 0, 0); PG8_STAGE(PG8_SA(1, 1), a1 + hstepA, voffA);
            PG8_WAIT_V(8); PG8_WAIT_L(0); PG8_BAR; PG8_MMA(0, 0, At, B0); PG8_MMA(0, 1, At, B1); PG8_BAR; PG8_SCHED;
            PG8_LDA(At, 0, 1); PG8_STAGE(PG8_SB(0, 0), b2, voffB); PG8_STAGE(PG8_SB(0, 1), b2 + hstepB, voffB); PG8_STAGE(PG8_SA(0, 0), a2, voffA);
            PG8_WAIT_V(8); PG8_WAIT_L(0); PG8_BAR; PG8_MMA(1, 0, At, B0); PG8_MMA(1, 1, At, B1); PG8_BAR; PG8_SCHED;
            PG8_LDB(B0, 1, 0); PG8_LDB(B1, 1, 1); PG8_SCHED; PG8_LDA(At, 1, 0); PG8_STAGE(PG8_SA(0, 1), a2 + hstepA, voffA);
            PG8_WAIT_V(8); PG8_WAIT_L(0); PG8_BAR; PG8_MMA(0, 0, At, B0); PG8_MMA(0, 1, At, B1); PG8_BAR; PG8_SCHED;
            PG8_LDA(At, 1, 1); PG8_STAGE(PG8_SB(1, 0), b3, voffB); PG8_STAGE(PG8_SB(1, 1), b3 + hstepB, voffB); PG8_STAGE(PG8_SA(1, 0), a3, voffA);
            PG8_WAIT_V(8); PG8_WAIT_L(0); PG8_BAR; PG8_MMA(1, 0, At, B0); PG8_MMA(1, 1, At, B1); PG8_BAR; PG8_SCHED;
            } else {
            PG8_LDB(B0, 0, 0); PG8_SCHED; PG8_LDA(At, 0, 0); PG8_STAGE(PG8_SA(1, 1), a1 + hstepA, voffA);
            PG8_WAIT_L(8); PG8_BAR; PG8_WAIT_L(0); PG8_MMA(0, 0, At, B0); PG8_BAR; PG8_SCHED;
            PG8_LDB(B1, 0, 1); PG8_STAGE(PG8_SB(0, 0), b2, voffB);
            PG8_BAR; PG8_WAIT_L(0); PG8_MMA(0, 1, At, B1); PG8_BAR;
            PG8_LDA(At, 0, 1); PG8_STAGE(PG8_SA(0, 0), a2, voffA);
            PG8_BAR; PG8_WAIT_L(0); PG8_MMA(1, 0, At, B0); PG8_BAR; PG8_SCHED;
            PG8_STAGE(PG8_SB(0, 1), b2 + hstepB, voffB);
            PG8_WAIT_V(6); PG8_BAR; PG8_MMA(1, 1, At, B1); PG8_BAR;
            PG8_LDB(B0, 1, 0); PG8_SCHED; PG8_LDA(At, 1, 0); PG8_STAGE(PG8_SA(0, 1), a2 + hstepA, voffA);
            PG8_WAIT_L(8); PG8_BAR; PG8_WAIT_L(0); PG8_MMA(0, 0, At, B0); PG8_BAR; PG8_SCHED;
            PG8_LDB(B1, 1, 1); PG8_STAGE(PG8_SB(1, 0), b3, voffB);
            PG8_BAR; PG8_WAIT_L(0); PG8_MMA(0, 1, At, B1); PG8_BAR;
            PG8_LDA(At, 1, 1); PG8_STAGE(PG8_SA(1, 0), a3, voffA);
            PG8_BAR; PG8_WAIT_L(0); PG8_MMA(1, 0, At, B0); PG8_BAR; PG8_SCHED;
            PG8_STAGE(PG8_SB(1, 1), b3 + hstepB, voffB);
            PG8_WAIT_V(6); PG8_BAR; PG8_MMA(1, 1, At, B1); PG8_BAR;
            }
        }
        if constexpr (ALIGN_EPI) { if (wr == 0) PG8_BAR; }
        if constexpr (!Epi::AFTER_DRAIN) { if constexpr (Epi::PROBE_BIT == 29) E(acc, cur, wr, wc, fr, fq, ui); else E(acc, cur, wr, wc, fr, fq); if (DUPL(Epi::PROBE_BIT)) E(acc, cur, wr, wc, fr, fq); S.done(cur); }
        if (!has_next) break;
#pragma unroll
        for (int a = 0; a < 2; ++a)
#pragma unroll
            for (int b = 0; b < 2; ++b)
#pragma unroll
                for (int m = 0; m < 4; ++m)
#pragma unroll
                    for (int n = 0; n < 2; ++n) acc[a][b][m][n] = (f32x4){0.f, 0.f, 0.f, 0.f};
        cur = nxt; cA = nA; cB = nB; ++ui;
        if constexpr (ALIGN_EPI) { if (wr == 1) PG8_BAR; }
    }
    PG8_WAIT_V(0);
    if constexpr (!ALIGN_EPI) { if (wr == 0) PG8_BAR; }
    PG8_BAR;
    if constexpr (Epi::AFTER_DRAIN) { E.fused(acc, cur, wr, wc, fr, fq, lds, wid, lane); if (DUPL(Epi::PROBE_BIT)) { asm volatile("s_waitcnt lgkmcnt(0)" ::: "memory"); __builtin_amdgcn_s_barrier(); E.fused(acc, cur, wr, wc, fr, fq, lds, wid, lane); } S.done(cur); }
#undef PG8_SA
#undef PG8_SB
#undef PG8_STAGE
#undef PG8_LDA
#undef PG8_LDB
#undef PG8_MMA
#undef PG8_WAIT_V
#undef PG8_WAIT_L
#undef PG8_BAR
#undef PG8_SCHED
}
}

#define GAS __attribute__((address_space(1)))
#define LAS __attribute__((address_space(3)))
#define XB_TMO      128
#define XB_XCNT(j)  (256  + 64 * (j))
#define XB_XSUB(j)  (1280 + 64 * (j))
#define XB_XGEN(j)  (2304 + 64 * (j))
#define XB_TOP      3328
#define XB_TOPGEN   3392
#define XCD_BAR_WORDS 3456
#define XB_SPIN_CAP (1u << 18)
__device__ __forceinline__ unsigned xb_ld(unsigned* p)              { return __hip_atomic_load(p, __ATOMIC_RELAXED, __HIP_MEMORY_SCOPE_AGENT); }
__device__ __forceinline__ unsigned xb_add(unsigned* p, unsigned v) { return __hip_atomic_fetch_add(p, v, __ATOMIC_RELAXED, __HIP_MEMORY_SCOPE_AGENT); }
__device__ __forceinline__ unsigned xb_xcc_id() { return (unsigned)__builtin_amdgcn_s_getreg((3 << 11) | 20) & 0xFu; }
#define XB_SPIN(cond, bar) do { unsigned _sp = 0; while (cond) { __builtin_amdgcn_s_sleep(1); \
    if ((++_sp & 255u) == 0u) { if (xb_ld(&(bar)[XB_TMO])) break; if (_sp > XB_SPIN_CAP) { atomicAdd(&(bar)[XB_TMO], 1u); break; } } } } while (0)
struct XcdBarrier { unsigned* bar; unsigned x; volatile LAS unsigned* st; };
__device__ __forceinline__ XcdBarrier xcd_barrier_post(unsigned* bar, volatile LAS unsigned* st) {
    XcdBarrier b; b.bar = bar; b.x = xb_xcc_id(); b.st = st;
    if (threadIdx.x == 0) (void)xb_add(&bar[XB_XCNT(b.x)], 1u);
    return b;
}
__device__ __forceinline__ void xcd_barrier_complete(unsigned* bar, unsigned x, unsigned& nloc, unsigned& nx) {
    const unsigned G = gridDim.x * gridDim.y * gridDim.z;
    unsigned sum, cnt, mine, sp = 0u;
    for (;;) {
        sum = 0u; cnt = 0u; mine = 0u;
#pragma unroll
        for (unsigned j = 0; j < 16; ++j) { const unsigned c = xb_ld(&bar[XB_XCNT(j)]); sum += c; cnt += (c > 0u) ? 1u : 0u; mine = (j == x) ? c : mine; }
        if (sum == G) break;
        __builtin_amdgcn_s_sleep(1);
        if ((++sp & 255u) == 0u) { if (xb_ld(&bar[XB_TMO])) break; if (sp > XB_SPIN_CAP) { atomicAdd(&bar[XB_TMO], 1u); break; } }
    }
    nloc = mine > 0u ? mine : 1u; nx = cnt > 0u ? cnt : 1u;
}
__device__ __forceinline__ void xcd_barrier(const XcdBarrier& b) {
    asm volatile("s_waitcnt vmcnt(0)" ::: "memory");
    __syncthreads();
    if (threadIdx.x == 0) {
        unsigned* bar = b.bar;
        __builtin_amdgcn_s_waitcnt(0);
        unsigned nloc = b.st[0], nx = b.st[1];
        if (nloc == 0u) { xcd_barrier_complete(bar, b.x, nloc, nx); b.st[0] = nloc; b.st[1] = nx; }
        const unsigned old = xb_add(&bar[XB_XSUB(b.x)], 1u);
        const unsigned gen = old / nloc;
        if (old + 1u == (gen + 1u) * nloc) {
            __builtin_amdgcn_fence(__ATOMIC_RELEASE, "agent");
            asm volatile("s_waitcnt vmcnt(0)" ::: "memory");
            const unsigned og = xb_add(&bar[XB_TOP], 1u);
            const unsigned tg = og / nx;
            asm volatile("buffer_inv sc1" ::: "memory");
            if (og + 1u == (tg + 1u) * nx) xb_add(&bar[XB_TOPGEN], 1u);
            else XB_SPIN(xb_ld(&bar[XB_TOPGEN]) == tg, bar);
            xb_add(&bar[XB_XGEN(b.x)], 1u);
            asm volatile("s_waitcnt vmcnt(0)" ::: "memory");
        } else {
            asm volatile("buffer_inv sc1" ::: "memory");
            XB_SPIN(xb_ld(&bar[XB_XGEN(b.x)]) == gen, bar);
            asm volatile("s_waitcnt vmcnt(0)" ::: "memory");
        }
    }
    __syncthreads();
}

constexpr int LDS_BYTES = 147456;
constexpr int MISC_OFF = 131072 + 320;
constexpr int CW_BAR = 4096;
#ifndef MK_SINGLE
#define MK_SINGLE 1
#endif
constexpr int NPHASE = 11;
struct Args { Ctx C; int ph_lo, ph_hi; };
__global__ void __launch_bounds__(NT, 2) fwd_mega(Args args) {
    extern __shared__ __attribute__((aligned(16))) unsigned char lds_raw[];
    float* lds = (float*)lds_raw;
    PG8_LAS unsigned char* L3 = (PG8_LAS unsigned char*)lds_raw;
    const Ctx& C = args.C;
    unsigned char* ws = C.ws;
    volatile LAS unsigned* MISC = (volatile LAS unsigned*)((LAS unsigned char*)lds_raw + MISC_OFF);
    if (threadIdx.x < 32) MISC[threadIdx.x] = 0u;
    __syncthreads();
    XcdBarrier bar; bar.bar = (unsigned*)(ws + WS_CTL) + CW_BAR; bar.x = 0; bar.st = nullptr;
    if (MK_SINGLE) bar = xcd_barrier_post((unsigned*)(ws + WS_CTL) + CW_BAR, MISC + 8);
    const int lo = args.ph_lo, hi = args.ph_hi;
#define IN(k) (lo <= (k) && (k) < hi)
#define SEAM(k) do { if (IN(k) && IN((k) + 1)) { xcd_barrier(bar); if (DUPL(31)) xcd_barrier(bar); } } while (0)
#define PH(k, BODY) do { if (IN(k)) { BODY; if (DUPL(k)) { BODY; } } } while (0)
#define GEMM_PH(EPI, EINIT, AP, BP, NN, KK, LDA, AL) GEMM_PH2(EPI, EINIT, AP, BP, NN, KK, LDA, AL, false)
#define GEMM_PH2(EPI, EINIT, AP, BP, NN, KK, LDA, AL, TA) do { pg8::Gemm g{(const bf16*)(AP), (const bf16*)(BP), M, NN, KK, LDA, TA, true}; pg8::StaticOrder S; S.init(M, NN, (int)gridDim.x, (int)blockIdx.x); \
        pg8::EPI E EINIT; pg8::gemm_phase<pg8::EPI, pg8::StaticOrder, AL, true>(L3, g, S, E); } while (0)
    const float* COS = (const float*)(ws + WS_COS); const float* SIN = (const float*)(ws + WS_SIN);
    PH(0, p0_prologue(C, lds));
    SEAM(0);
    PH(1, GEMM_PH(EpiZ, ({(bf16*)(ws + WS_Z), NZ, (float*)(ws + WS_SSQQ), (float*)(ws + WS_SSQKV), (float*)(ws + WS_SSQPE)}), ws + WS_A, ws + WS_WIN, NZ, DM, DM, true));
    SEAM(1);
    const bool p1_first = ((blockIdx.x >> 3) & 1) != 0;
    if (p1_first) { PH(4, gla::pass1(C, lds_raw)); }
    PH(2, GEMM_PH2(EpiQ, ({(const float*)(ws + WS_SSQQ), C.q_head_norm, COS, SIN, (bf16*)(ws + WS_QF), EPS, QSCALE}), (const bf16*)(ws + WS_Z) + (ZC_CQ >> 5) * 512, ws + WS_WUQ, 1024, QRANK, NZ, false, true));
    __syncthreads();
    PH(3, GEMM_PH2(EpiKV, ({(const float*)(ws + WS_SSQKV), (const float*)(ws + WS_SSQPE), C.k_head_norm, COS, SIN, (const bf16*)(ws + WS_Z), (bf16*)(ws + WS_KF), (bf16*)(ws + WS_VF), EPS}), (const bf16*)(ws + WS_Z) + (ZC_CKV >> 5) * 512, ws + WS_WUKV, 1024, KVRANK, NZ, false, true));
    __syncthreads();
    if (!p1_first) { PH(4, gla::pass1(C, lds_raw)); }
    SEAM(4);
    PH(5, (gla_scan(C), p0_late_weights(C, lds)));
    SEAM(5);
    PH(6, att::attn_phase(C, (char*)lds_raw));
    PH(7, gla::pass2(C, lds_raw));
    SEAM(7);
    PH(8, GEMM_PH2(EpiOutProjG, ({C.x, C.out, (bf16*)(ws + WS_A), (float*)(ws + WS_SSQ)}), ws + WS_B, ws + WS_WO, DM, DM, DM, true, true));
    SEAM(8);
    if (IN(9)) {
        PG8_LAS float* rtab = (PG8_LAS float*)(L3 + 131072 + 1024);
        pg8::StaticOrder So; So.init(M, DFF, (int)gridDim.x, (int)blockIdx.x);
        for (int idx = threadIdx.x; idx < 4 * 256; idx += NT) { pg8::Unit uu; const int i = idx >> 8, row = idx & 255;
            if (So.next(i, uu)) { const f32x4* sp = (const f32x4*)(ws + WS_SSQ) + (size_t)(uu.pm * 256 + row) * 4; const f32x4 s4 = (sp[0] + sp[1]) + (sp[2] + sp[3]);
                rtab[idx] = __builtin_amdgcn_rsqf(((s4[0] + s4[1]) + (s4[2] + s4[3])) * (1.0f / DM) + EPS); } }
        __syncthreads();
    }
    PH(9, GEMM_PH2(EpiUpG, ({(const PG8_LAS float*)(L3 + 131072 + 1024), (bf16*)(ws + WS_H)}), ws + WS_A, ws + WS_WUP, DFF, DM, DM, true, true));
    SEAM(9);
    PH(10, GEMM_PH2(EpiDownG, ({(const bf16*)(ws + WS_A), C.out}), ws + WS_H, ws + WS_WDN, DM, DFF, DFF, true, true));

#undef IN
#undef SEAM
}

extern "C" void kernel_launch(void* const* d_in, const int* in_sizes, int n_in, void* d_out, int out_size, void* d_ws, size_t ws_size, hipStream_t stream) {
    static int grid = 0;
    if (grid == 0) {
        if (n_in != 17 || in_sizes[0] != M * DM || out_size != M * DM || ws_size < WS_END) { fprintf(stderr, "kernel_launch: unexpected shapes (n_in %d in0 %d out %d ws %zu)\n", n_in, n_in > 0 ? in_sizes[0] : -1, out_size, ws_size); grid = -1; return; }
        int dev = 0, cus = 0, per_cu = 0;
        if (hipGetDevice(&dev) != hipSuccess || hipDeviceGetAttribute(&cus, hipDeviceAttributeMultiprocessorCount, dev) != hipSuccess) { fprintf(stderr, "kernel_launch: device query failed\n"); grid = -1; return; }
        if (hipFuncSetAttribute((const void*)fwd_mega, hipFuncAttributeMaxDynamicSharedMemorySize, LDS_BYTES) != hipSuccess) { fprintf(stderr, "kernel_launch: hipFuncSetAttribute failed\n"); grid = -1; return; }
        if (hipOccupancyMaxActiveBlocksPerMultiprocessor(&per_cu, (const void*)fwd_mega, NT, LDS_BYTES) != hipSuccess || per_cu < 1) fprintf(stderr, "kernel_launch: note: occupancy query reports %d workgroups per CU\n", per_cu);
        (void)hipGetLastError();
        grid = cus;
    }
    if (grid < 0) return;
    Args a{};
    Ctx& C = a.C;
    C.x = (const float*)d_in[0]; C.pos = (const int*)d_in[1]; C.attn_norm = (const float*)d_in[2]; C.w_in = (const float*)d_in[3]; C.w_gate_up = (const float*)d_in[4];
    C.b_gate = (const float*)d_in[5]; C.gla_out_norm = (const float*)d_in[6]; C.q_a_norm = (const float*)d_in[7]; C.w_uq = (const float*)d_in[8]; C.kv_a_norm = (const float*)d_in[9];
    C.w_ukv = (const float*)d_in[10]; C.q_head_norm = (const float*)d_in[11]; C.k_head_norm = (const float*)d_in[12]; C.w_out = (const float*)d_in[13]; C.mlp_norm = (const float*)d_in[14];
    C.w_up = (const float*)d_in[15]; C.w_down = (const float*)d_in[16]; C.out = (float*)d_out; C.ws = (unsigned char*)d_ws;
    if (MK_SINGLE) {
        if (hipMemsetAsync((char*)d_ws + WS_CTL, 0, CTL_ZERO_BYTES, stream) != hipSuccess) { fprintf(stderr, "kernel_launch: memset failed\n"); return; }
        a.ph_lo = 0; a.ph_hi = NPHASE;
        hipLaunchKernelGGL(fwd_mega, dim3(grid), dim3(NT), LDS_BYTES, stream, a);
        if (DUPL(23)) { (void)hipMemsetAsync((char*)d_ws + WS_CTL, 0, CTL_ZERO_BYTES, stream); hipLaunchKernelGGL(fwd_mega, dim3(grid), dim3(NT), LDS_BYTES, stream, a); }
    } else {
        for (int s = 0; s < NPHASE; ++s) { a.ph_lo = s; a.ph_hi = s + 1; hipLaunchKernelGGL(fwd_mega, dim3(grid), dim3(NT), LDS_BYTES, stream, a); }
    }
}
```

Measured before the change: 635.2 us.

## Fold RMSNorm gain into weights, add group barriers, new attention pipeline

```diff
diff --git a/kernel.hip b/kernel.hip
--- a/kernel.hip
+++ b/kernel.hip
@@ -18,6 +18,8 @@
 constexpr size_t MiB = 1u << 20;
 constexpr size_t WS_CTL = 0;
 constexpr size_t WS_WIN = 1 * MiB, WS_WUQ = 5 * MiB, WS_WUKV = 6 * MiB, WS_WO = 7 * MiB, WS_WUP = 9 * MiB, WS_WDN = 17 * MiB;
+constexpr size_t WS_RS = 768 * 1024;
+constexpr size_t WS_CUM = 236 * MiB;
 constexpr size_t WS_SSQ = 25 * MiB, WS_DEC = 512 * 1024, WS_COS = 26 * MiB, WS_SIN = 27 * MiB;
 constexpr size_t CTL_ZERO_BYTES = 64 * 1024;
 constexpr size_t WS_SSQQ = 5 * MiB + 512 * 1024, WS_SSQKV = 5 * MiB + 768 * 1024, WS_SSQPE = 6 * MiB + 512 * 1024;
@@ -73,7 +75,7 @@
     const float* wp = W + (size_t)(k0 + (lane >> 5)) * Nsrc + scc;
     float v[32];
 #pragma unroll
-    for (int i = 0; i < 32; ++i) v[i] = wp[(size_t)(2 * i) * Nsrc];
+    for (int i = 0; i < 32; ++i) v[i] = __builtin_nontemporal_load(&wp[(size_t)(2 * i) * Nsrc]);
 #pragma unroll
     for (int i = 0; i < 32; ++i) { const int kk = 2 * i + (lane >> 5); float t = v[i] * keep; if (GAIN) t *= kgain[k0 + kk]; scr[kk * 33 + (lane & 31)] = t; }
     asm volatile("s_waitcnt lgkmcnt(0)" ::: "memory");
@@ -95,31 +97,29 @@
         (void)wo; (void)wup; (void)wdn; (void)I_O; (void)I_UP; (void)I_DN;
         for (int it = gw_; it < NITEMS; it += NGW_) {
             int r = it;
-            if (r < I_IN) { p0_transpose_item<false>(C.w_in, DM, DPROJ, NZ, win, nullptr, scr, r, lane_, MapWin{}); continue; } r -= I_IN;
+            if (r < I_IN) { p0_transpose_item<true>(C.w_in, DM, DPROJ, NZ, win, C.attn_norm, scr, r, lane_, MapWin{}); continue; } r -= I_IN;
             if (r < I_UQ) { p0_transpose_item<true>(C.w_uq, QRANK, MH * DQK, 1024, wuq, C.q_a_norm, scr, r, lane_, MapUq{}); continue; } r -= I_UQ;
             p0_transpose_item<true>(C.w_ukv, KVRANK, 1024, 1024, wukv, C.kv_a_norm, scr, r, lane_, MapId{});
         }
     }
     const int lane = otid() & 63; const int gw = (int)(gt >> 6), NGW = (int)(GT >> 6);
-    bf16* XN = (bf16*)(C.ws + WS_A); float* COS = (float*)(C.ws + WS_COS); float* SIN = (float*)(C.ws + WS_SIN);
-    f32x4 gn[4];
-#pragma unroll
-    for (int j = 0; j < 4; ++j) gn[j] = ((const f32x4*)C.attn_norm)[lane + 64 * j];
+    bf16* XN = (bf16*)(C.ws + WS_A); float* RS = (float*)(C.ws + WS_RS); float* COS = (float*)(C.ws + WS_COS); float* SIN = (float*)(C.ws + WS_SIN);
     for (int m = gw; m < M; m += 2 * NGW) {
         const int m2 = m + NGW;
         const f32x4* xa = (const f32x4*)(C.x + (size_t)m * DM) + lane; const f32x4* xb = (const f32x4*)(C.x + (size_t)(m2 < M ? m2 : m) * DM) + lane;
         f32x4 va[4], vb[4]; float sa = 0.f, sb = 0.f;
 #pragma unroll
-        for (int j = 0; j < 4; ++j) { va[j] = xa[64 * j]; vb[j] = xb[64 * j]; }
+        for (int j = 0; j < 4; ++j) { va[j] = __builtin_nontemporal_load(&xa[64 * j]); vb[j] = __builtin_nontemporal_load(&xb[64 * j]); }
 #pragma unroll
         for (int j = 0; j < 4; ++j) { sa += (va[j].x * va[j].x + va[j].y * va[j].y) + (va[j].z * va[j].z + va[j].w * va[j].w); sb += (vb[j].x * vb[j].x + vb[j].y * vb[j].y) + (vb[j].z * vb[j].z + vb[j].w * vb[j].w); }
         const float ra = rsqrtf(wave_sum(sa) * (1.f / DM) + EPS), rb = rsqrtf(wave_sum(sb) * (1.f / DM) + EPS);
-        u32x2* oa = (u32x2*)(XN + (size_t)m * DM) + lane; u32x2* ob = (u32x2*)(XN + (size_t)m2 * DM) + lane;
-#pragma unroll
-        for (int j = 0; j < 4; ++j) { u32x2 w; w.x = pk2(va[j].x * ra * gn[j].x, va[j].y * ra * gn[j].y); w.y = pk2(va[j].z * ra * gn[j].z, va[j].w * ra * gn[j].w); oa[64 * j] = w; }
-        if (m2 < M) {
-#pragma unroll
-            for (int j = 0; j < 4; ++j) { u32x2 w; w.x = pk2(vb[j].x * rb * gn[j].x, vb[j].y * rb * gn[j].y); w.y = pk2(vb[j].z * rb * gn[j].z, vb[j].w * rb * gn[j].w); ob[64 * j] = w; } }
+        bf16* oa = XN + ((size_t)(m >> 4) * 32 + (lane >> 3)) * 512 + (m & 15) * 32 + 4 * (lane & 7); bf16* ob = XN + ((size_t)(m2 >> 4) * 32 + (lane >> 3)) * 512 + (m2 & 15) * 32 + 4 * (lane & 7);
+#pragma unroll
+        for (int j = 0; j < 4; ++j) { u32x2 w; w.x = pk2(va[j].x, va[j].y); w.y = pk2(va[j].z, va[j].w); *(u32x2*)(oa + j * 8 * 512) = w; }
+        if (lane == 0) RS[m] = ra;
+        if (m2 < M) { if (lane == 0) RS[m2] = rb;
+#pragma unroll
+            for (int j = 0; j < 4; ++j) { u32x2 w; w.x = pk2(vb[j].x, vb[j].y); w.y = pk2(vb[j].z, vb[j].w); *(u32x2*)(ob + j * 8 * 512) = w; } }
     }
     for (size_t i = gt; i < (size_t)M * 16; i += GT) { const int m = (int)(i >> 4), f = (int)(i & 15);
         const float invf = exp2f(-(float)(2 * f) * (1.f / 32.f) * 13.287712379549449f);
@@ -148,16 +148,16 @@
 __device__ __forceinline__ float log_gate(float gl) { const float ls = fminf(gl, 0.f) - LN2 * __builtin_amdgcn_logf(1.f + fexp(-fabsf(gl))); return fmaxf(ls * (1.f / 16.f), -1.f); }
 __device__ __forceinline__ float silu_f(float g) { return g * __builtin_amdgcn_rcpf(1.f + fexp(-g)); }
 __device__ __forceinline__ void gla_scan(const Ctx& C) {
-    const float* CKV = (const float*)(C.ws + WS_CKV); const float* DEC = (const float*)(C.ws + WS_DEC); bf16* PREV = (bf16*)(C.ws + WS_A);
+    const bf16* CKV = (const bf16*)(C.ws + WS_CKV); const float* DEC = (const float*)(C.ws + WS_DEC); bf16* PREV = (bf16*)C.out;
     if (otid() >= 256) return;
     for (int e = blockIdx.x * 256 + otid(); e < BATCH * GH * 128 * 64; e += gridDim.x * 256) {
         const int d = e & 63, v = (e >> 6) & 127, bh = e >> 13; float st = 0.f;
-        for (int n0 = 0; n0 < NCH; n0 += 16) {
-            float cv[16], dv[16];
-#pragma unroll
-            for (int i = 0; i < 16; ++i) { const size_t u = (size_t)bh * NCH + n0 + i; cv[i] = CKV[(u * 128 + v) * 64 + d]; dv[i] = DEC[u * 64 + d]; }
-#pragma unroll
-            for (int i = 0; i < 16; ++i) { const size_t u = (size_t)bh * NCH + n0 + i; PREV[(u * 128 + v) * 64 + d] = (bf16)f2bf(st); st = dv[i] * st + cv[i]; }
+        for (int n0 = 0; n0 < NCH; n0 += 32) {
+            float cv[32], dv[32];
+#pragma unroll
+            for (int i = 0; i < 32; ++i) { const size_t u = (size_t)bh * NCH + n0 + i; cv[i] = bf2f(__builtin_nontemporal_load(&CKV[(u * 128 + v) * 64 + d])); dv[i] = DEC[u * 64 + d]; }
+#pragma unroll
+            for (int i = 0; i < 32; ++i) { const size_t u = (size_t)bh * NCH + n0 + i; PREV[(u * 128 + v) * 64 + d] = (bf16)f2bf(st); st = dv[i] * st + cv[i]; }
         }
     }
 }
@@ -216,7 +216,7 @@
 #define ATT_DMA(t, s) do { glds16(ksrc0 + (long)(t) * 6144, (unsigned)__builtin_amdgcn_readfirstlane(kdst0 + (s) * KSLOT)); \
         if (wid < 4) glds16(ksrc1 + (long)(t) * 6144, (unsigned)__builtin_amdgcn_readfirstlane(kdst1 + (s) * KSLOT)); \
         glds16(vsrc + (long)(t) * 4096, (unsigned)__builtin_amdgcn_readfirstlane(vdst + (s) * VSLOT)); } while (0)
-    ATT_DMA(0, 0);
+    ATT_DMA(0, 0); ATT_DMA(1, 1);
     bf16x8 qr[6];
 #pragma unroll
     for (int d0 = 0; d0 < 6; ++d0) qr[d0] = *reinterpret_cast<const bf16x8*>(&Qw[(long)r32 * QP + d0 * 16 + hi * 8]);
@@ -226,6 +226,8 @@
     const int vlane = ((lane >> 4) & 1) * 32 + (lane & 3) * 8 + (4 * hi + ((lane & 15) >> 2)) * 64;
     u32x4 pw0 = (u32x4){0u, 0u, 0u, 0u}, pw1 = pw0, pw2 = pw0, pw3 = pw0;
     s16x4 vlo[8], vhi[8]; f32x16 p0 = f32x16{}, p1 = f32x16{};
+#pragma unroll
+    for (int i = 0; i < 8; ++i) { vlo[i] = (s16x4){0, 0, 0, 0}; vhi[i] = vlo[i]; }
 #define ATT_KRD(slot, d0) do { ka[slot] = *(const __attribute__((address_space(3))) bf16x8*)(kp + (d0) * 2048); kb[slot] = *(const __attribute__((address_space(3))) bf16x8*)(kp + (d0) * 2048 + 512); } while (0)
 #define ATT_VRD(i) do { vlo[i] = vtr(vp + (((i) >> 2) * 4096 + ((i) & 3) * 1024)); vhi[i] = vtr(vp + (((i) >> 2) * 4096 + ((i) & 3) * 1024 + 512)); } while (0)
 #define ATT_QK(s) do { \
@@ -270,15 +272,32 @@
         o[0] = __builtin_amdgcn_mfma_f32_32x32x16_bf16(__builtin_bit_cast(bf16x8, pw2), ATT_VFR(2), o[0], 0, 0, 0); o[1] = __builtin_amdgcn_mfma_f32_32x32x16_bf16(__builtin_bit_cast(bf16x8, pw2), ATT_VFR(6), o[1], 0, 0, 0); \
         o[0] = __builtin_amdgcn_mfma_f32_32x32x16_bf16(__builtin_bit_cast(bf16x8, pw3), ATT_VFR(3), o[0], 0, 0, 0); o[1] = __builtin_amdgcn_mfma_f32_32x32x16_bf16(__builtin_bit_cast(bf16x8, pw3), ATT_VFR(7), o[1], 0, 0, 0); \
     } while (0)
+#define ATT_MM(acc, a, b) acc = __builtin_amdgcn_mfma_f32_32x32x16_bf16(a, b, acc, 0, 0, 0)
+#define ATT_PWV(k) __builtin_bit_cast(bf16x8, pw##k)
+#define ATT_PVQK(s) do { \
+        const lds_cptr kp = shm3 + LDS_K + (s) * KSLOT + hi * 1024 + r32 * 16; const lds_cptr vp = shm3 + LDS_V + (s) * VSLOT + vlane; \
+        bf16x8 ka[3], kb[3]; \
+        ATT_KRD(0, 0); ATT_KRD(1, 1); ATT_SBAR(); \
+        ATT_KRD(2, 2); p0 = __builtin_amdgcn_mfma_f32_32x32x16_bf16(ka[0], qr[0], negm, 0, 0, 0); p1 = __builtin_amdgcn_mfma_f32_32x32x16_bf16(kb[0], qr[0], negm, 0, 0, 0); \
+        ATT_MM(o[0], ATT_PWV(0), ATT_VFR(0)); ATT_SBAR(); \
+        ATT_KRD(0, 3); ATT_MM(p0, ka[1], qr[1]); ATT_MM(p1, kb[1], qr[1]); \
+        ATT_MM(o[1], ATT_PWV(0), ATT_VFR(4)); ATT_SBAR(); ATT_VRD(0); ATT_VRD(4); ATT_SBAR(); \
+        ATT_KRD(1, 4); ATT_MM(p0, ka[2], qr[2]); ATT_MM(p1, kb[2], qr[2]); \
+        ATT_MM(o[0], ATT_PWV(1), ATT_VFR(1)); ATT_MM(o[1], ATT_PWV(1), ATT_VFR(5)); ATT_SBAR(); ATT_VRD(1); ATT_VRD(5); ATT_SBAR(); \
+        ATT_KRD(2, 5); ATT_MM(p0, ka[0], qr[3]); ATT_MM(p1, kb[0], qr[3]); \
+        ATT_MM(o[0], ATT_PWV(2), ATT_VFR(2)); ATT_MM(o[1], ATT_PWV(2), ATT_VFR(6)); ATT_SBAR(); ATT_VRD(2); ATT_VRD(6); ATT_SBAR(); \
+        ATT_MM(p0, ka[1], qr[4]); ATT_MM(p1, kb[1], qr[4]); ATT_MM(o[0], ATT_PWV(3), ATT_VFR(3)); ATT_SBAR(); \
+        ATT_MM(p0, ka[2], qr[5]); ATT_MM(p1, kb[2], qr[5]); ATT_MM(o[1], ATT_PWV(3), ATT_VFR(7)); ATT_SBAR(); ATT_VRD(3); ATT_VRD(7); ATT_SBAR(); \
+    } while (0)
     int s_cur = 0, s_prev = 2;
     if (wid < 4) __builtin_amdgcn_s_setprio(1);
     if (wid < 4) {
         for (int t = 0; t < NTL; ++t) {
             ATT_WAIT_BAR0();
             const int s_next = (s_cur == 2) ? 0 : s_cur + 1;
-            if (t + 1 < NTL) ATT_DMA(t + 1, s_next);
-            if (t >= 1 && t - 1 <= tmax) { ATT_SM(t - 1); ATT_PV(s_prev); }
-            if (t <= tmax) ATT_QK(s_cur);
+            if (t >= 1 && t + 1 < NTL) ATT_DMA(t + 1, s_next);
+            if (t >= 1 && t - 1 <= tmax) ATT_SM(t - 1);
+            if (t <= tmax + 1) ATT_PVQK(s_cur);
             asm volatile("" : "+v"(o[0]), "+v"(o[1]), "+v"(p0), "+v"(p1));
             s_prev = s_cur; s_cur = s_next;
         }
@@ -287,9 +306,9 @@
         for (int t = 0; t < NTL; ++t) {
             ATT_WAIT_BAR0();
             const int s_next = (s_cur == 2) ? 0 : s_cur + 1;
-            if (t + 1 < NTL) ATT_DMA(t + 1, s_next);
-            if (t >= 1 && t - 1 <= tmax) ATT_PV(s_prev);
-            if (t <= tmax) { ATT_QK(s_cur); ATT_SM(t); }
+            if (t >= 1 && t + 1 < NTL) ATT_DMA(t + 1, s_next);
+            if (t <= tmax + 1) ATT_PVQK(s_cur);
+            if (t <= tmax) ATT_SM(t);
             asm volatile("" : "+v"(o[0]), "+v"(o[1]));
             s_prev = s_cur; s_cur = s_next;
         }
@@ -320,6 +339,118 @@
 #undef ATT_VRD
 #undef ATT_VFR
 #undef ATT_PV
+#undef ATT_PVQK
+#undef ATT_MM
+#undef ATT_PWV
+}
+
+__device__ __forceinline__ void attn_unit16(int b, int h, int qb, const bf16* Q, const bf16* K, const bf16* V, bf16* O, char* shm) {
+    const int tid = threadIdx.x, lane = tid & 63, li = lane & 15, g = lane >> 4; const int wid = __builtin_amdgcn_readfirstlane(tid >> 6);
+    const long rowbase = (long)b * SEQ; const int q0 = qb * 256; const int NTL = 4 * qb + 4, tmax = 4 * qb + (wid >> 1);
+    const bf16* Qw = Q + (rowbase + q0 + wid * 32) * QP + h * DQK;
+    const long bh = (long)b * MH + h;
+    const bf16* ksrc0 = K + (bh * 128 * 12 + wid) * 512 + lane * 8;
+    const bf16* ksrc1 = K + (bh * 128 * 12 + 8 + (wid & 3)) * 512 + lane * 8;
+    const bf16* vsrc = V + (bh * 128 * 2 + (wid >> 2)) * 2048 + (16 * (wid & 3) + (lane >> 2)) * 32 + (lane & 3) * 8;
+    const unsigned lds0 = (unsigned)(uintptr_t)shm;
+    const unsigned kdst0 = lds0 + LDS_K + wid * 1024, kdst1 = lds0 + LDS_K + (8 + (wid & 3)) * 1024, vdst = lds0 + LDS_V + wid * 1024;
+#define ATT_DMA(t, s) do { glds16(ksrc0 + (long)(t) * 6144, (unsigned)__builtin_amdgcn_readfirstlane(kdst0 + (s) * KSLOT)); \
+        if (wid < 4) glds16(ksrc1 + (long)(t) * 6144, (unsigned)__builtin_amdgcn_readfirstlane(kdst1 + (s) * KSLOT)); \
+        glds16(vsrc + (long)(t) * 4096, (unsigned)__builtin_amdgcn_readfirstlane(vdst + (s) * VSLOT)); } while (0)
+    ATT_DMA(0, 0); ATT_DMA(1, 1);
+    bf16x8 qf[2][3];
+#pragma unroll
+    for (int qt = 0; qt < 2; ++qt)
+#pragma unroll
+        for (int ks = 0; ks < 3; ++ks) qf[qt][ks] = *reinterpret_cast<const bf16x8*>(&Qw[(long)(16 * qt + li) * QP + 32 * ks + 8 * g]);
+    asm volatile("" :: "v"(qf[0][0]), "v"(qf[0][1]), "v"(qf[0][2]), "v"(qf[1][0]), "v"(qf[1][1]), "v"(qf[1][2]));
+    const f32x4 zf = {0.f, 0.f, 0.f, 0.f};
+    f32x4 s[2][4], o[2][4]; u32x4 pw[2][2]; s16x4 vlo[2][4], vhi[2][4];
+#pragma unroll
+    for (int i = 0; i < 2; ++i)
+#pragma unroll
+        for (int j = 0; j < 4; ++j) { s[i][j] = zf; o[i][j] = zf; vlo[i][j] = (s16x4){0, 0, 0, 0}; vhi[i][j] = vlo[i][j]; }
+    pw[0][0] = (u32x4){0u, 0u, 0u, 0u}; pw[0][1] = pw[0][0]; pw[1][0] = pw[0][0]; pw[1][1] = pw[0][0];
+    float la0 = 0.f, la1 = 0.f, la2 = 0.f, la3 = 0.f;
+    const lds_cptr shm3 = (lds_cptr)shm;
+    const int koff = li * 16 + g * 1024, voff = (4 * g + (li >> 2)) * 64 + (li & 3) * 8;
+#define A16_VF(b_, d_) (bf16x8){vlo[b_][d_][0], vlo[b_][d_][1], vlo[b_][d_][2], vlo[b_][d_][3], vhi[b_][d_][0], vhi[b_][d_][1], vhi[b_][d_][2], vhi[b_][d_][3]}
+#define A16_P(q_, b_) __builtin_bit_cast(bf16x8, pw[q_][b_])
+#define A16_VRD(b_, d_) do { vlo[b_][d_] = vtr(vp + ((2 * (b_)) * 1024 + ((d_) >> 1) * 4096 + ((d_) & 1) * 32)); vhi[b_][d_] = vtr(vp + ((2 * (b_) + 1) * 1024 + ((d_) >> 1) * 4096 + ((d_) & 1) * 32)); } while (0)
+#define A16_PVQK(sl) do { \
+        const lds_cptr kp = shm3 + LDS_K + (sl) * KSLOT + koff; const lds_cptr vp = shm3 + LDS_V + (sl) * VSLOT + voff; \
+        bf16x8 kf[5]; \
+        kf[0] = *(const __attribute__((address_space(3))) bf16x8*)(kp + 0); kf[1] = *(const __attribute__((address_space(3))) bf16x8*)(kp + 256); kf[2] = *(const __attribute__((address_space(3))) bf16x8*)(kp + 512); kf[3] = *(const __attribute__((address_space(3))) bf16x8*)(kp + 768); ATT_SBAR(); \
+        kf[4] = *(const __attribute__((address_space(3))) bf16x8*)(kp + 4096); s[0][0] = __builtin_amdgcn_mfma_f32_16x16x32_bf16(kf[0], qf[0][0], zf, 0, 0, 0); s[1][0] = __builtin_amdgcn_mfma_f32_16x16x32_bf16(kf[0], qf[1][0], zf, 0, 0, 0); o[0][0] = __builtin_amdgcn_mfma_f32_16x16x32_bf16(A16_VF(0, 0), A16_P(0, 0), o[0][0], 0, 0, 0); o[1][0] = __builtin_amdgcn_mfma_f32_16x16x32_bf16(A16_VF(0, 0), A16_P(1, 0), o[1][0], 0, 0, 0); ATT_SBAR(); \
+        kf[0] = *(const __attribute__((address_space(3))) bf16x8*)(kp + 4352); s[0][1] = __builtin_amdgcn_mfma_f32_16x16x32_bf16(kf[1], qf[0][0], zf, 0, 0, 0); s[1][1] = __builtin_amdgcn_mfma_f32_16x16x32_bf16(kf[1], qf[1][0], zf, 0, 0, 0); o[0][0] = __builtin_amdgcn_mfma_f32_16x16x32_bf16(A16_VF(1, 0), A16_P(0, 1), o[0][0], 0, 0, 0); o[1][0] = __builtin_amdgcn_mfma_f32_16x16x32_bf16(A16_VF(1, 0), A16_P(1, 1), o[1][0], 0, 0, 0); ATT_SBAR(); A16_VRD(0, 0); A16_VRD(1, 0); ATT_SBAR(); \
+        kf[1] = *(const __attribute__((address_space(3))) bf16x8*)(kp + 4608); s[0][2] = __builtin_amdgcn_mfma_f32_16x16x32_bf16(kf[2], qf[0][0], zf, 0, 0, 0); s[1][2] = __builtin_amdgcn_mfma_f32_16x16x32_bf16(kf[2], qf[1][0], zf, 0, 0, 0); o[0][1] = __builtin_amdgcn_mfma_f32_16x16x32_bf16(A16_VF(0, 1), A16_P(0, 0), o[0][1], 0, 0, 0); o[1][1] = __builtin_amdgcn_mfma_f32_16x16x32_bf16(A16_VF(0, 1), A16_P(1, 0), o[1][1], 0, 0, 0); ATT_SBAR(); \
+        kf[2] = *(const __attribute__((address_space(3))) bf16x8*)(kp + 4864); s[0][3] = __builtin_amdgcn_mfma_f32_16x16x32_bf16(kf[3], qf[0][0], zf, 0, 0, 0); s[1][3] = __builtin_amdgcn_mfma_f32_16x16x32_bf16(kf[3], qf[1][0], zf, 0, 0, 0); o[0][1] = __builtin_amdgcn_mfma_f32_16x16x32_bf16(A16_VF(1, 1), A16_P(0, 1), o[0][1], 0, 0, 0); o[1][1] = __builtin_amdgcn_mfma_f32_16x16x32_bf16(A16_VF(1, 1), A16_P(1, 1), o[1][1], 0, 0, 0); ATT_SBAR(); A16_VRD(0, 1); A16_VRD(1, 1); ATT_SBAR(); \
+        kf[3] = *(const __attribute__((address_space(3))) bf16x8*)(kp + 8192); s[0][0] = __builtin_amdgcn_mfma_f32_16x16x32_bf16(kf[4], qf[0][1], s[0][0], 0, 0, 0); s[1][0] = __builtin_amdgcn_mfma_f32_16x16x32_bf16(kf[4], qf[1][1], s[1][0], 0, 0, 0); o[0][2] = __builtin_amdgcn_mfma_f32_16x16x32_bf16(A16_VF(0, 2), A16_P(0, 0), o[0][2], 0, 0, 0); o[1][2] = __builtin_amdgcn_mfma_f32_16x16x32_bf16(A16_VF(0, 2), A16_P(1, 0), o[1][2], 0, 0, 0); ATT_SBAR(); \
+        kf[4] = *(const __attribute__((address_space(3))) bf16x8*)(kp + 8448); s[0][1] = __builtin_amdgcn_mfma_f32_16x16x32_bf16(kf[0], qf[0][1], s[0][1], 0, 0, 0); s[1][1] = __builtin_amdgcn_mfma_f32_16x16x32_bf16(kf[0], qf[1][1], s[1][1], 0, 0, 0); o[0][2] = __builtin_amdgcn_mfma_f32_16x16x32_bf16(A16_VF(1, 2), A16_P(0, 1), o[0][2], 0, 0, 0); o[1][2] = __builtin_amdgcn_mfma_f32_16x16x32_bf16(A16_VF(1, 2), A16_P(1, 1), o[1][2], 0, 0, 0); ATT_SBAR(); A16_VRD(0, 2); A16_VRD(1, 2); ATT_SBAR(); \
+        kf[0] = *(const __attribute__((address_space(3))) bf16x8*)(kp + 8704); s[0][2] = __builtin_amdgcn_mfma_f32_16x16x32_bf16(kf[1], qf[0][1], s[0][2], 0, 0, 0); s[1][2] = __builtin_amdgcn_mfma_f32_16x16x32_bf16(kf[1], qf[1][1], s[1][2], 0, 0, 0); o[0][3] = __builtin_amdgcn_mfma_f32_16x16x32_bf16(A16_VF(0, 3), A16_P(0, 0), o[0][3], 0, 0, 0); o[1][3] = __builtin_amdgcn_mfma_f32_16x16x32_bf16(A16_VF(0, 3), A16_P(1, 0), o[1][3], 0, 0, 0); ATT_SBAR(); \
+        kf[1] = *(const __attribute__((address_space(3))) bf16x8*)(kp + 8960); s[0][3] = __builtin_amdgcn_mfma_f32_16x16x32_bf16(kf[2], qf[0][1], s[0][3], 0, 0, 0); s[1][3] = __builtin_amdgcn_mfma_f32_16x16x32_bf16(kf[2], qf[1][1], s[1][3], 0, 0, 0); o[0][3] = __builtin_amdgcn_mfma_f32_16x16x32_bf16(A16_VF(1, 3), A16_P(0, 1), o[0][3], 0, 0, 0); o[1][3] = __builtin_amdgcn_mfma_f32_16x16x32_bf16(A16_VF(1, 3), A16_P(1, 1), o[1][3], 0, 0, 0); ATT_SBAR(); A16_VRD(0, 3); A16_VRD(1, 3); ATT_SBAR(); \
+        s[0][0] = __builtin_amdgcn_mfma_f32_16x16x32_bf16(kf[3], qf[0][2], s[0][0], 0, 0, 0); s[1][0] = __builtin_amdgcn_mfma_f32_16x16x32_bf16(kf[3], qf[1][2], s[1][0], 0, 0, 0); ATT_SBAR(); \
+        s[0][1] = __builtin_amdgcn_mfma_f32_16x16x32_bf16(kf[4], qf[0][2], s[0][1], 0, 0, 0); s[1][1] = __builtin_amdgcn_mfma_f32_16x16x32_bf16(kf[4], qf[1][2], s[1][1], 0, 0, 0); ATT_SBAR(); \
+        s[0][2] = __builtin_amdgcn_mfma_f32_16x16x32_bf16(kf[0], qf[0][2], s[0][2], 0, 0, 0); s[1][2] = __builtin_amdgcn_mfma_f32_16x16x32_bf16(kf[0], qf[1][2], s[1][2], 0, 0, 0); ATT_SBAR(); \
+        s[0][3] = __builtin_amdgcn_mfma_f32_16x16x32_bf16(kf[1], qf[0][2], s[0][3], 0, 0, 0); s[1][3] = __builtin_amdgcn_mfma_f32_16x16x32_bf16(kf[1], qf[1][2], s[1][3], 0, 0, 0); ATT_SBAR(); \
+    } while (0)
+#define A16_PV() do { ATT_SBAR(); o[0][0] = __builtin_amdgcn_mfma_f32_16x16x32_bf16(A16_VF(0, 0), A16_P(0, 0), o[0][0], 0, 0, 0); o[1][0] = __builtin_amdgcn_mfma_f32_16x16x32_bf16(A16_VF(0, 0), A16_P(1, 0), o[1][0], 0, 0, 0); o[0][0] = __builtin_amdgcn_mfma_f32_16x16x32_bf16(A16_VF(1, 0), A16_P(0, 1), o[0][0], 0, 0, 0); o[1][0] = __builtin_amdgcn_mfma_f32_16x16x32_bf16(A16_VF(1, 0), A16_P(1, 1), o[1][0], 0, 0, 0); o[0][1] = __builtin_amdgcn_mfma_f32_16x16x32_bf16(A16_VF(0, 1), A16_P(0, 0), o[0][1], 0, 0, 0); o[1][1] = __builtin_amdgcn_mfma_f32_16x16x32_bf16(A16_VF(0, 1), A16_P(1, 0), o[1][1], 0, 0, 0); o[0][1] = __builtin_amdgcn_mfma_f32_16x16x32_bf16(A16_VF(1, 1), A16_P(0, 1), o[0][1], 0, 0, 0); o[1][1] = __builtin_amdgcn_mfma_f32_16x16x32_bf16(A16_VF(1, 1), A16_P(1, 1), o[1][1], 0, 0, 0); o[0][2] = __builtin_amdgcn_mfma_f32_16x16x32_bf16(A16_VF(0, 2), A16_P(0, 0), o[0][2], 0, 0, 0); o[1][2] = __builtin_amdgcn_mfma_f32_16x16x32_bf16(A16_VF(0, 2), A16_P(1, 0), o[1][2], 0, 0, 0); o[0][2] = __builtin_amdgcn_mfma_f32_16x16x32_bf16(A16_VF(1, 2), A16_P(0, 1), o[0][2], 0, 0, 0); o[1][2] = __builtin_amdgcn_mfma_f32_16x16x32_bf16(A16_VF(1, 2), A16_P(1, 1), o[1][2], 0, 0, 0); o[0][3] = __builtin_amdgcn_mfma_f32_16x16x32_bf16(A16_VF(0, 3), A16_P(0, 0), o[0][3], 0, 0, 0); o[1][3] = __builtin_amdgcn_mfma_f32_16x16x32_bf16(A16_VF(0, 3), A16_P(1, 0), o[1][3], 0, 0, 0); o[0][3] = __builtin_amdgcn_mfma_f32_16x16x32_bf16(A16_VF(1, 3), A16_P(0, 1), o[0][3], 0, 0, 0); o[1][3] = __builtin_amdgcn_mfma_f32_16x16x32_bf16(A16_VF(1, 3), A16_P(1, 1), o[1][3], 0, 0, 0); } while (0)
+#define A16_SM() do { \
+        { const float e0 = __builtin_amdgcn_exp2f(s[0][0][0]), e1 = __builtin_amdgcn_exp2f(s[0][0][1]), e2 = __builtin_amdgcn_exp2f(s[0][0][2]), e3 = __builtin_amdgcn_exp2f(s[0][0][3]); asm("v_add_f32 %0, %0, %1" : "+v"(la0) : "v"(e0)); asm("v_add_f32 %0, %0, %1" : "+v"(la1) : "v"(e1)); asm("v_add_f32 %0, %0, %1" : "+v"(la0) : "v"(e2)); asm("v_add_f32 %0, %0, %1" : "+v"(la1) : "v"(e3)); pw[0][0].x = cvtpk_s(e0, e1); pw[0][0].y = cvtpk_s(e2, e3); } \
+        { const float e0 = __builtin_amdgcn_exp2f(s[0][1][0]), e1 = __builtin_amdgcn_exp2f(s[0][1][1]), e2 = __builtin_amdgcn_exp2f(s[0][1][2]), e3 = __builtin_amdgcn_exp2f(s[0][1][3]); asm("v_add_f32 %0, %0, %1" : "+v"(la0) : "v"(e0)); asm("v_add_f32 %0, %0, %1" : "+v"(la1) : "v"(e1)); asm("v_add_f32 %0, %0, %1" : "+v"(la0) : "v"(e2)); asm("v_add_f32 %0, %0, %1" : "+v"(la1) : "v"(e3)); pw[0][0].z = cvtpk_s(e0, e1); pw[0][0].w = cvtpk_s(e2, e3); } \
+        { const float e0 = __builtin_amdgcn_exp2f(s[0][2][0]), e1 = __builtin_amdgcn_exp2f(s[0][2][1]), e2 = __builtin_amdgcn_exp2f(s[0][2][2]), e3 = __builtin_amdgcn_exp2f(s[0][2][3]); asm("v_add_f32 %0, %0, %1" : "+v"(la0) : "v"(e0)); asm("v_add_f32 %0, %0, %1" : "+v"(la1) : "v"(e1)); asm("v_add_f32 %0, %0, %1" : "+v"(la0) : "v"(e2)); asm("v_add_f32 %0, %0, %1" : "+v"(la1) : "v"(e3)); pw[0][1].x = cvtpk_s(e0, e1); pw[0][1].y = cvtpk_s(e2, e3); } \
+        { const float e0 = __builtin_amdgcn_exp2f(s[0][3][0]), e1 = __builtin_amdgcn_exp2f(s[0][3][1]), e2 = __builtin_amdgcn_exp2f(s[0][3][2]), e3 = __builtin_amdgcn_exp2f(s[0][3][3]); asm("v_add_f32 %0, %0, %1" : "+v"(la0) : "v"(e0)); asm("v_add_f32 %0, %0, %1" : "+v"(la1) : "v"(e1)); asm("v_add_f32 %0, %0, %1" : "+v"(la0) : "v"(e2)); asm("v_add_f32 %0, %0, %1" : "+v"(la1) : "v"(e3)); pw[0][1].z = cvtpk_s(e0, e1); pw[0][1].w = cvtpk_s(e2, e3); } \
+        { const float e0 = __builtin_amdgcn_exp2f(s[1][0][0]), e1 = __builtin_amdgcn_exp2f(s[1][0][1]), e2 = __builtin_amdgcn_exp2f(s[1][0][2]), e3 = __builtin_amdgcn_exp2f(s[1][0][3]); asm("v_add_f32 %0, %0, %1" : "+v"(la2) : "v"(e0)); asm("v_add_f32 %0, %0, %1" : "+v"(la3) : "v"(e1)); asm("v_add_f32 %0, %0, %1" : "+v"(la2) : "v"(e2)); asm("v_add_f32 %0, %0, %1" : "+v"(la3) : "v"(e3)); pw[1][0].x = cvtpk_s(e0, e1); pw[1][0].y = cvtpk_s(e2, e3); } \
+        { const float e0 = __builtin_amdgcn_exp2f(s[1][1][0]), e1 = __builtin_amdgcn_exp2f(s[1][1][1]), e2 = __builtin_amdgcn_exp2f(s[1][1][2]), e3 = __builtin_amdgcn_exp2f(s[1][1][3]); asm("v_add_f32 %0, %0, %1" : "+v"(la2) : "v"(e0)); asm("v_add_f32 %0, %0, %1" : "+v"(la3) : "v"(e1)); asm("v_add_f32 %0, %0, %1" : "+v"(la2) : "v"(e2)); asm("v_add_f32 %0, %0, %1" : "+v"(la3) : "v"(e3)); pw[1][0].z = cvtpk_s(e0, e1); pw[1][0].w = cvtpk_s(e2, e3); } \
+        { const float e0 = __builtin_amdgcn_exp2f(s[1][2][0]), e1 = __builtin_amdgcn_exp2f(s[1][2][1]), e2 = __builtin_amdgcn_exp2f(s[1][2][2]), e3 = __builtin_amdgcn_exp2f(s[1][2][3]); asm("v_add_f32 %0, %0, %1" : "+v"(la2) : "v"(e0)); asm("v_add_f32 %0, %0, %1" : "+v"(la3) : "v"(e1)); asm("v_add_f32 %0, %0, %1" : "+v"(la2) : "v"(e2)); asm("v_add_f32 %0, %0, %1" : "+v"(la3) : "v"(e3)); pw[1][1].x = cvtpk_s(e0, e1); pw[1][1].y = cvtpk_s(e2, e3); } \
+        { const float e0 = __builtin_amdgcn_exp2f(s[1][3][0]), e1 = __builtin_amdgcn_exp2f(s[1][3][1]), e2 = __builtin_amdgcn_exp2f(s[1][3][2]), e3 = __builtin_amdgcn_exp2f(s[1][3][3]); asm("v_add_f32 %0, %0, %1" : "+v"(la2) : "v"(e0)); asm("v_add_f32 %0, %0, %1" : "+v"(la3) : "v"(e1)); asm("v_add_f32 %0, %0, %1" : "+v"(la2) : "v"(e2)); asm("v_add_f32 %0, %0, %1" : "+v"(la3) : "v"(e3)); pw[1][1].z = cvtpk_s(e0, e1); pw[1][1].w = cvtpk_s(e2, e3); } \
+    } while (0)
+    int s_cur = 0, s_prev = 2; (void)s_prev;
+    if (wid < 4) __builtin_amdgcn_s_setprio(1);
+    if (wid < 4) {
+        for (int t = 0; t < NTL; ++t) {
+            ATT_WAIT_BAR0();
+            const int s_next = (s_cur == 2) ? 0 : s_cur + 1;
+            if (t >= 1 && t + 1 < NTL) ATT_DMA(t + 1, s_next);
+            if (t >= 1 && t - 1 <= tmax) A16_SM();
+            if (t <= tmax + 1) A16_PVQK(s_cur);
+            s_prev = s_cur; s_cur = s_next;
+        }
+        if (NTL - 1 <= tmax) { A16_SM(); A16_PV(); }
+    } else {
+        for (int t = 0; t < NTL; ++t) {
+            ATT_WAIT_BAR0();
+            const int s_next = (s_cur == 2) ? 0 : s_cur + 1;
+            if (t >= 1 && t + 1 < NTL) ATT_DMA(t + 1, s_next);
+            if (t <= tmax + 1) A16_PVQK(s_cur);
+            if (t <= tmax) A16_SM();
+            s_prev = s_cur; s_cur = s_next;
+        }
+        if (NTL - 1 <= tmax) A16_PV();
+    }
+    __builtin_amdgcn_s_setprio(0);
+    float l0 = la0 + la1, l1 = la2 + la3;
+    l0 += __shfl_xor(l0, 16); l0 += __shfl_xor(l0, 32); l1 += __shfl_xor(l1, 16); l1 += __shfl_xor(l1, 32);
+    const float ri0 = __builtin_amdgcn_rcpf(l0), ri1 = __builtin_amdgcn_rcpf(l1);
+    const long orow0 = rowbase + q0 + wid * 32; const int ocol0 = 512 + h * MV;
+    { bf16* stg = (bf16*)(shm + LDS_OST) + wid * 2048;
+#pragma unroll
+        for (int qt = 0; qt < 2; ++qt)
+#pragma unroll
+            for (int dvt = 0; dvt < 4; ++dvt) { const float ri = qt ? ri1 : ri0; u32x2 w; w.x = cvtpk_s(o[qt][dvt][0] * ri, o[qt][dvt][1] * ri); w.y = cvtpk_s(o[qt][dvt][2] * ri, o[qt][dvt][3] * ri);
+                *(u32x2*)(stg + (16 * qt + li) * 64 + 16 * dvt + 4 * g) = w; }
+        asm volatile("s_waitcnt lgkmcnt(0)" ::: "memory");
+#pragma unroll
+        for (int i = 0; i < 4; ++i) { const int row = i * 8 + (lane >> 3), ch = lane & 7; const u32x4 v = *(const u32x4*)(stg + row * 64 + ch * 8); const long r = orow0 + row; const int c = ocol0 + ch * 8;
+            *(u32x4*)(O + ((r >> 4) * 32 + (c >> 5)) * 512 + (r & 15) * 32 + (c & 31)) = v; } }
+    asm volatile("s_waitcnt lgkmcnt(0)\n\ts_barrier" ::: "memory");
+#undef ATT_DMA
+#undef A16_VF
+#undef A16_P
+#undef A16_VRD
+#undef A16_PVQK
+#undef A16_PV
+#undef A16_SM
 }
 __device__ __forceinline__ void attn_phase(const Ctx& C, char* lds) {
     const bf16* QF = (const bf16*)(C.ws + WS_QF); const bf16* KF = (const bf16*)(C.ws + WS_KF); const bf16* VF = (const bf16*)(C.ws + WS_VF); bf16* O = (bf16*)(C.ws + WS_B);
@@ -331,7 +462,7 @@
     const float sbound = 9.7980f * 1.4427f * 1.02f * gq * gk;
     const bool nomax = __builtin_amdgcn_readfirstlane((int)(sbound < 64.f)) != 0;
     for (int i = vcu; i < BATCH * MH * 32; i += G) { const int bh = (i & 255) >> 4, s = i & 15, qb = (i < 256) ? 31 - s : s;
-        if (nomax) attn_unit<8, true>(bh >> 3, bh & 7, qb, QF, KF, VF, O, lds); else attn_unit<8, false>(bh >> 3, bh & 7, qb, QF, KF, VF, O, lds); }
+        if (nomax) attn_unit16(bh >> 3, bh & 7, qb, QF, KF, VF, O, lds); else attn_unit<8, false>(bh >> 3, bh & 7, qb, QF, KF, VF, O, lds); }
     __syncthreads();
 }
 }
@@ -385,11 +516,13 @@
 struct Raw { u32x4 q, k, v0, v1, g0, g1, z0, z1; bf16x8 pf[4]; };
 template <bool P2>
 __device__ __forceinline__ void load_raw(const Ctx& C, int u, Raw& R) {
-    const bf16* Z = (const bf16*)(C.ws + WS_Z); const bf16* PREV = (const bf16*)(C.ws + WS_A);
+    const bf16* Z = (const bf16*)(C.ws + WS_Z); const bf16* PREV = (const bf16*)C.out;
     const int tid = threadIdx.x, lane = tid & 63, r32 = lane & 31, hi = lane >> 5, c = tid >> 3, dc = tid & 7; const int wv = __builtin_amdgcn_readfirstlane(tid >> 6);
     const int n = u % NCH, h = (u / NCH) % GH, b = u / (NCH * GH); const int row0 = b * SEQ + n * 64;
     const size_t rl_ = (size_t)(row0 + lane);
-    R.k = *(const u32x4*)(Z + ztile(rl_, ZC_K + h * 64 + 8 * wv)); R.g0 = *(const u32x4*)(Z + ztile(rl_, ZC_GATE)); R.g1 = *(const u32x4*)(Z + ztile(rl_, ZC_GATE + 8));
+    R.k = *(const u32x4*)(Z + ztile(rl_, ZC_K + h * 64 + 8 * wv));
+    if (!P2) { R.g0 = *(const u32x4*)(Z + ztile(rl_, ZC_GATE)); R.g1 = *(const u32x4*)(Z + ztile(rl_, ZC_GATE + 8)); }
+    else { R.g0 = (u32x4){0u, 0u, 0u, 0u}; R.g1 = R.g0; }
     { const int j = tid >> 4, cc = tid & 15; R.v0 = *(const u32x4*)(Z + ztile((size_t)(row0 + j), ZC_V + h * 128 + cc * 8)); R.v1 = *(const u32x4*)(Z + ztile((size_t)(row0 + 32 + j), ZC_V + h * 128 + cc * 8)); }
     if (P2) { R.q = *(const u32x4*)(Z + ztile(rl_, ZC_Q + h * 64 + 8 * wv)); const size_t rc_ = (size_t)(row0 + c); R.z0 = *(const u32x4*)(Z + ztile(rc_, ZC_G + h * 128 + 16 * dc)); R.z1 = *(const u32x4*)(Z + ztile(rc_, ZC_G + h * 128 + 16 * dc + 8));
         const int cb = wv & 3;
@@ -400,20 +533,20 @@
     const int tid = threadIdx.x, j = tid >> 4, cc = tid & 15;
     *(u32x4*)(lds + L_VIMG + (cc >> 2) * 4096 + j * 64 + (cc & 3) * 16) = R.v0; *(u32x4*)(lds + L_VIMG + (cc >> 2) * 4096 + (32 + j) * 64 + (cc & 3) * 16) = R.v1;
 }
-__device__ __forceinline__ void pass1(const Ctx& C, unsigned char* lds) {
-    float* CKV = (float*)(C.ws + WS_CKV); float* DEC = (float*)(C.ws + WS_DEC);
+__device__ __forceinline__ void pass1(const Ctx& C, unsigned char* lds, int ustart, int ustep, int uend) {
+    bf16* CKV = (bf16*)(C.ws + WS_CKV); float* DEC = (float*)(C.ws + WS_DEC);
     const int tid = threadIdx.x, lane = tid & 63, r32 = lane & 31, hi = lane >> 5, c = tid >> 3, dc = tid & 7; const int wv = __builtin_amdgcn_readfirstlane(tid >> 6);
     const unsigned lds0 = (unsigned)(uintptr_t)lds; const int lpart = ((lane >> 4) & 1) * 32 + (lane & 3) * 8 + (4 * hi + ((lane & 15) >> 2)) * 64;
-    const int NU = BATCH * GH * NCH, G = (int)gridDim.x;
     __syncthreads(); stage_gate(C, lds);
-    Raw cur; if ((int)blockIdx.x < NU) load_raw<false>(C, (int)blockIdx.x, cur);
-    for (int u = blockIdx.x; u < NU; u += G) {
+    Raw cur; if (ustart < uend) load_raw<false>(C, ustart, cur);
+    for (int u = ustart; u < uend; u += ustep) {
         const int h = (u / NCH) % GH;
-        Raw nxt = cur; if (u + G < NU) load_raw<false>(C, u + G, nxt);
+        Raw nxt = cur; if (u + ustep < uend) load_raw<false>(C, u + ustep, nxt);
         GLA_BAR();
         store_vimg(cur, lds);
         float kv[8]; unpack8(cur.k, kv);
         float cum[8], tot[8]; cum_rows(cur.g0, cur.g1, h, lds, cum, tot);
+        { f32x4* cp = (f32x4*)(C.ws + WS_CUM) + ((size_t)u * 512 + wv * 64 + lane) * 2; cp[0] = (f32x4){cum[0], cum[1], cum[2], cum[3]}; cp[1] = (f32x4){cum[4], cum[5], cum[6], cum[7]}; }
 #pragma unroll
         for (int j = 0; j < 8; ++j) kv[j] *= fexp(tot[j] - cum[j]);
         *(u32x4*)(lds + L_QIMG + (wv >> 2) * 4096 + lane * 64 + (wv & 3) * 16) = pack8(kv);
@@ -427,7 +560,7 @@
 #pragma unroll
         for (int ks = 0; ks < 4; ++ks) o = __builtin_amdgcn_mfma_f32_32x32x16_bf16(af[ks], bfr[ks], o, 0, 0, 0);
 #pragma unroll
-        for (int r = 0; r < 16; ++r) CKV[((size_t)u * 128 + 32 * vb + crow(r, hi)) * 64 + 32 * db + r32] = o[r];
+        for (int r = 0; r < 16; ++r) CKV[((size_t)u * 128 + 32 * vb + crow(r, hi)) * 64 + 32 * db + r32] = (bf16)f2bf(o[r]);
         cur = nxt;
     }
     __syncthreads();
@@ -442,15 +575,17 @@
     f32x4 gn[4];
 #pragma unroll
     for (int i = 0; i < 4; ++i) gn[i] = *(const f32x4*)(C.gla_out_norm + 16 * dc + 4 * i);
-    __syncthreads(); stage_gate(C, lds);
+    __syncthreads();
     Raw cur; if ((int)blockIdx.x < NU) load_raw<true>(C, (int)blockIdx.x, cur);
+    const f32x4* CUMP = (const f32x4*)(C.ws + WS_CUM) + (size_t)(wv * 64 + lane) * 2;
+    f32x4 cc0 = (f32x4){0.f, 0.f, 0.f, 0.f}, cc1 = cc0; if ((int)blockIdx.x < NU) { cc0 = CUMP[(size_t)blockIdx.x * 1024]; cc1 = CUMP[(size_t)blockIdx.x * 1024 + 1]; }
     for (int u = blockIdx.x; u < NU; u += G) {
         const int n = u % NCH, h = (u / NCH) % GH, b = u / (NCH * GH); const int row0 = b * SEQ + n * 64;
-        Raw nxt = cur; if (u + G < NU) load_raw<true>(C, u + G, nxt);
+        Raw nxt = cur; f32x4 nc0 = cc0, nc1 = cc1; if (u + G < NU) { load_raw<true>(C, u + G, nxt); nc0 = CUMP[(size_t)(u + G) * 1024]; nc1 = CUMP[(size_t)(u + G) * 1024 + 1]; }
         GLA_BAR();
         store_vimg(cur, lds);
         float qv[8], kv[8]; unpack8(cur.q, qv); unpack8(cur.k, kv);
-        float cum[8], tot[8]; cum_rows(cur.g0, cur.g1, h, lds, cum, tot);
+        const float cum[8] = {cc0.x, cc0.y, cc0.z, cc0.w, cc1.x, cc1.y, cc1.z, cc1.w};
 #pragma unroll
         for (int j = 0; j < 8; ++j) { qv[j] *= 0.125f * fexp(cum[j]); kv[j] *= fexp(-cum[j]); }
         *(u32x4*)(lds + L_QIMG + wv * 1024 + lane * 16) = pack8(qv); *(u32x4*)(lds + L_KIMG + wv * 1024 + lane * 16) = pack8(kv);
@@ -498,7 +633,7 @@
             for (int i = 0; i < 8; ++i) { w0[i] = ov[i] * rn * gv[i] * silu_f(g0[i]); w1[i] = ov[8 + i] * rn * gv[8 + i] * silu_f(g1[i]); }
             { const int c0 = h * 128 + 16 * dc; bf16* mp = MIX + ((row >> 4) * 32 + (c0 >> 5)) * 512 + (row & 15) * 32 + (c0 & 31);
               *(u32x4*)mp = pack8(w0); *(u32x4*)(mp + 8) = pack8(w1); } }
-        cur = nxt;
+        cur = nxt; cc0 = nc0; cc1 = nc1;
     }
     __syncthreads();
 }
@@ -554,21 +689,23 @@
 };
 struct EpiZ {
     static constexpr bool PERM = true, AFTER_DRAIN = false; static constexpr int PROBE_BIT = 27;
-    bf16_t* O; int ldc; float* ssqq; float* ssqkv; float* ssqpe;
-    __device__ __forceinline__ void operator()(const f32x4 (&acc)[2][2][4][2], const Unit& u, int wr, int wc, int fr, int fq) const {
+    bf16_t* O; int ldc; float* ssqq; float* ssqkv; float* ssqpe; const PG8_LAS float* rtz;
+    __device__ __forceinline__ void operator()(const f32x4 (&acc)[2][2][4][2], const Unit& u, int wr, int wc, int fr, int fq) const { (*this)(acc, u, wr, wc, fr, fq, 0); }
+    __device__ __forceinline__ void operator()(const f32x4 (&acc)[2][2][4][2], const Unit& u, int wr, int wc, int fr, int fq, int ui) const {
         const int row0 = u.pm * BM + wr * 64 + fr, col0 = u.pn * BM + wc * 32 + 8 * fq;
 #pragma unroll
         for (int ai = 0; ai < 2; ++ai)
 #pragma unroll
             for (int m = 0; m < 4; ++m) { const int r = row0 + ai * HALF + m * 16; bf16_t* rowp = O + ((size_t)(r >> 4) * (ldc >> 5) + (col0 >> 5)) * 512 + (r & 15) * 32 + (col0 & 31); float sq[2];
-#pragma unroll
-                for (int bj = 0; bj < 2; ++bj) { const f32x4 v0 = acc[ai][bj][m][0], v1 = acc[ai][bj][m][1];
+                const float rs = rtz[(ui & 3) * 256 + wr * 64 + fr + ai * HALF + m * 16];
+#pragma unroll
+                for (int bj = 0; bj < 2; ++bj) { const f32x4 v0 = acc[ai][bj][m][0] * rs, v1 = acc[ai][bj][m][1] * rs;
                     u32x4 w; w.x = cvt_pk_bf16(v0[0], v0[1]); w.y = cvt_pk_bf16(v0[2], v0[3]); w.z = cvt_pk_bf16(v1[0], v1[1]); w.w = cvt_pk_bf16(v1[2], v1[3]);
                     st16_wt(rowp + bj * 4 * 512, w);
                     sq[bj] = ((v0[0] * v0[0] + v0[1] * v0[1]) + (v0[2] * v0[2] + v0[3] * v0[3])) + ((v1[0] * v1[0] + v1[1] * v1[1]) + (v1[2] * v1[2] + v1[3] * v1[3])); }
-                if (u.pn == 6) { float s = sq[0] + sq[1]; s += __shfl_xor(s, 16); s += __shfl_xor(s, 32); if (fq == 0) ssqq[(size_t)r * 4 + wc] = s; }
-                else if (u.pn == 7) { float s = sq[0]; s += __shfl_xor(s, 16); s += __shfl_xor(s, 32); if (fq == 0) ssqkv[(size_t)r * 4 + wc] = s;
-                    if (wc == 0) { float t = sq[1]; t += __shfl_xor(t, 16); t += __shfl_xor(t, 32); if (fq == 0) ssqpe[r] = t; } } }
+                if (u.pn == 6) { float s = sq[0] + sq[1]; s += __shfl_xor(s, 16); s += __shfl_xor(s, 32); if (fq == 0) __hip_atomic_store(ssqq + (size_t)r * 4 + wc, s, __ATOMIC_RELAXED, __HIP_MEMORY_SCOPE_AGENT); }
+                else if (u.pn == 7) { float s = sq[0]; s += __shfl_xor(s, 16); s += __shfl_xor(s, 32); if (fq == 0) __hip_atomic_store(ssqkv + (size_t)r * 4 + wc, s, __ATOMIC_RELAXED, __HIP_MEMORY_SCOPE_AGENT);
+                    if (wc == 0) { float t = sq[1]; t += __shfl_xor(t, 16); t += __shfl_xor(t, 32); if (fq == 0) __hip_atomic_store(ssqpe + r, t, __ATOMIC_RELAXED, __HIP_MEMORY_SCOPE_AGENT); } } }
     }
 };
 struct EpiQ {
@@ -714,28 +851,31 @@
     const float* x; float* x1; bf16_t* x1b; float* ssq;
     __device__ __forceinline__ void operator()(const f32x4 (&acc)[2][2][4][2], const Unit& u, int wr, int wc, int fr, int fq) const {
         const int col0 = u.pn * BM + wc * 32 + 4 * fq;
-#pragma unroll
-        for (int ai = 0; ai < 2; ++ai) {
-            f32x4 xr[4][2][2];
-#pragma unroll
-            for (int m = 0; m < 4; ++m) { const size_t off = (size_t)(u.pm * BM + ai * HALF + wr * 64 + m * 16 + fr) * 1024 + col0;
+        u32x2v xw[2][4][2][2];
+#pragma unroll
+        for (int ai = 0; ai < 2; ++ai)
+#pragma unroll
+            for (int m = 0; m < 4; ++m) { const int r = u.pm * BM + ai * HALF + wr * 64 + m * 16 + fr;
 #pragma unroll
                 for (int bj = 0; bj < 2; ++bj)
 #pragma unroll
-                    for (int n = 0; n < 2; ++n) xr[m][bj][n] = *(const f32x4*)(x + off + bj * HALF + n * 16); }
-            __builtin_amdgcn_sched_barrier(0);
-#pragma unroll
-            for (int m = 0; m < 4; ++m) { const int r = u.pm * BM + ai * HALF + wr * 64 + m * 16 + fr; const size_t off = (size_t)r * 1024 + col0; float s = 0.f;
+                    for (int n = 0; n < 2; ++n) xw[ai][m][bj][n] = *(const u32x2v*)(x1b + ((size_t)(r >> 4) * 32 + ((col0 >> 5) + 4 * bj)) * 512 + (r & 15) * 32 + (col0 & 31) + 16 * n); }
+        __builtin_amdgcn_sched_barrier(0);
+#pragma unroll
+        for (int ai = 0; ai < 2; ++ai)
+#pragma unroll
+            for (int m = 0; m < 4; ++m) { const int r = u.pm * BM + ai * HALF + wr * 64 + m * 16 + fr; float s = 0.f;
 #pragma unroll
                 for (int bj = 0; bj < 2; ++bj)
 #pragma unroll
-                    for (int n = 0; n < 2; ++n) { const f32x4 t = xr[m][bj][n] + acc[ai][bj][m][n];
+                    for (int n = 0; n < 2; ++n) { const u32x2v xv = xw[ai][m][bj][n];
+                        const f32x4 xf = {__uint_as_float(xv.x << 16), __uint_as_float(xv.x & 0xffff0000u), __uint_as_float(xv.y << 16), __uint_as_float(xv.y & 0xffff0000u)};
+                        const f32x4 t = xf + acc[ai][bj][m][n];
                         u32x2v w; w.x = cvt_pk_bf16(t[0], t[1]); w.y = cvt_pk_bf16(t[2], t[3]);
                         *(u32x2v*)(x1b + ((size_t)(r >> 4) * 32 + ((col0 >> 5) + 4 * bj)) * 512 + (r & 15) * 32 + (col0 & 31) + 16 * n) = w;
                         s += (t[0] * t[0] + t[1] * t[1]) + (t[2] * t[2] + t[3] * t[3]); }
                 s += __shfl_xor(s, 16); s += __shfl_xor(s, 32);
                 if (fq == 0) ssq[(size_t)r * 16 + u.pn * 4 + wc] = s; }
-            asm volatile("" ::: "memory"); }
     }
 };
 struct EpiUpG {
@@ -772,7 +912,7 @@
 #pragma unroll
                 for (int bj = 0; bj < 2; ++bj)
 #pragma unroll
-                    for (int n = 0; n < 2; ++n) { const int r_ = u.pm * BM + ai * HALF + wr * 64 + m * 16 + fr; xw[ai][m][bj][n] = *(const u32x2v*)(x1b + ((size_t)(r_ >> 4) * 32 + ((col0 >> 5) + 4 * bj)) * 512 + (r_ & 15) * 32 + (col0 & 31) + 16 * n); } }
+                    for (int n = 0; n < 2; ++n) { const int r_ = u.pm * BM + ai * HALF + wr * 64 + m * 16 + fr; xw[ai][m][bj][n] = __builtin_nontemporal_load((const u32x2v*)(x1b + ((size_t)(r_ >> 4) * 32 + ((col0 >> 5) + 4 * bj)) * 512 + (r_ & 15) * 32 + (col0 & 31) + 16 * n)); } }
         __builtin_amdgcn_sched_barrier(0);
 #pragma unroll
         for (int ai = 0; ai < 2; ++ai)
@@ -877,7 +1017,7 @@
             }
         }
         if constexpr (ALIGN_EPI) { if (wr == 0) PG8_BAR; }
-        if constexpr (!Epi::AFTER_DRAIN) { if constexpr (Epi::PROBE_BIT == 29) E(acc, cur, wr, wc, fr, fq, ui); else E(acc, cur, wr, wc, fr, fq); if (DUPL(Epi::PROBE_BIT)) E(acc, cur, wr, wc, fr, fq); S.done(cur); }
+        if constexpr (!Epi::AFTER_DRAIN) { if constexpr (Epi::PROBE_BIT == 29 || Epi::PROBE_BIT == 27) E(acc, cur, wr, wc, fr, fq, ui); else E(acc, cur, wr, wc, fr, fq); if (DUPL(Epi::PROBE_BIT)) E(acc, cur, wr, wc, fr, fq); S.done(cur); }
         if (!has_next) break;
 #pragma unroll
         for (int a = 0; a < 2; ++a)
@@ -963,7 +1103,7 @@
             asm volatile("s_waitcnt vmcnt(0)" ::: "memory");
         } else {
             asm volatile("buffer_inv sc1" ::: "memory");
-            XB_SPIN(xb_ld(&bar[XB_XGEN(b.x)]) == gen, bar);
+            XB_SPIN(xb_ld(&bar[XB_TOPGEN]) == gen, bar);
             asm volatile("s_waitcnt vmcnt(0)" ::: "memory");
         }
     }
@@ -977,7 +1117,7 @@
 #define MK_SINGLE 1
 #endif
 constexpr int NPHASE = 11;
-struct Args { Ctx C; int ph_lo, ph_hi; };
+struct Args { Ctx C; int ph_lo, ph_hi, grp_ok; };
 __global__ void __launch_bounds__(NT, 2) fwd_mega(Args args) {
     extern __shared__ __attribute__((aligned(16))) unsigned char lds_raw[];
     float* lds = (float*)lds_raw;
@@ -999,19 +1139,93 @@
     const float* COS = (const float*)(ws + WS_COS); const float* SIN = (const float*)(ws + WS_SIN);
     PH(0, p0_prologue(C, lds));
     SEAM(0);
-    PH(1, GEMM_PH(EpiZ, ({(bf16*)(ws + WS_Z), NZ, (float*)(ws + WS_SSQQ), (float*)(ws + WS_SSQKV), (float*)(ws + WS_SSQPE)}), ws + WS_A, ws + WS_WIN, NZ, DM, DM, true));
-    SEAM(1);
+    if (IN(1)) {
+        PG8_LAS float* rtz = (PG8_LAS float*)(L3 + 131072 + 1024);
+        pg8::StaticOrder Sz; Sz.init(M, NZ, (int)gridDim.x, (int)blockIdx.x);
+        for (int idx = threadIdx.x; idx < 4 * 256; idx += NT) { pg8::Unit uz; if (Sz.next(idx >> 8, uz)) rtz[idx] = ((const float*)(ws + WS_RS))[uz.pm * 256 + (idx & 255)]; }
+        __syncthreads();
+    }
+    if (IN(1)) { const int slot_ = (((int)blockIdx.x >> 3) & 7) * 4; for (int i = 0; i < slot_; ++i) __builtin_amdgcn_s_sleep(3); __syncthreads(); }
+    PH(1, GEMM_PH2(EpiZ, ({(bf16*)(ws + WS_Z), NZ, (float*)(ws + WS_SSQQ), (float*)(ws + WS_SSQKV), (float*)(ws + WS_SSQPE), (const PG8_LAS float*)(L3 + 131072 + 1024)}), ws + WS_A, ws + WS_WIN, NZ, DM, DM, true, true));
+    int p1s = (int)blockIdx.x, p1d = (int)gridDim.x, p1e = BATCH * GH * NCH;
+    if (args.grp_ok) { pg8::StaticOrder Sg; Sg.init(M, 1024, (int)gridDim.x, (int)blockIdx.x); pg8::Unit ug; (void)Sg.next(0, ug);
+        p1s = ((ug.pm >> 5) * GH + ug.pn) * NCH + 4 * (ug.pm & 31); p1d = 1; p1e = p1s + 4; }
+    if (IN(1) && IN(2)) {
+        if (args.grp_ok) {
+            asm volatile("s_waitcnt vmcnt(0)" ::: "memory");
+            __syncthreads();
+            if (threadIdx.x == 0) {
+                pg8::StaticOrder Sg; Sg.init(M, 1024, (int)gridDim.x, (int)blockIdx.x); pg8::Unit ug; (void)Sg.next(0, ug);
+                unsigned* gc = (unsigned*)(ws + WS_CTL) + 10240 + 1024 + ug.pm * 16;
+                (void)xb_add(gc, 1u);
+                asm volatile("buffer_inv sc1" ::: "memory");
+                XB_SPIN(xb_ld(gc) < 4u, bar.bar);
+                asm volatile("s_waitcnt vmcnt(0)" ::: "memory");
+            }
+            __syncthreads();
+        } else xcd_barrier(bar);
+    }
     const bool p1_first = ((blockIdx.x >> 3) & 1) != 0;
-    if (p1_first) { PH(4, gla::pass1(C, lds_raw)); }
+    if (p1_first) { PH(4, gla::pass1(C, lds_raw, p1s, p1d, p1e)); }
     PH(2, GEMM_PH2(EpiQ, ({(const float*)(ws + WS_SSQQ), C.q_head_norm, COS, SIN, (bf16*)(ws + WS_QF), EPS, QSCALE}), (const bf16*)(ws + WS_Z) + (ZC_CQ >> 5) * 512, ws + WS_WUQ, 1024, QRANK, NZ, false, true));
     __syncthreads();
     PH(3, GEMM_PH2(EpiKV, ({(const float*)(ws + WS_SSQKV), (const float*)(ws + WS_SSQPE), C.k_head_norm, COS, SIN, (const bf16*)(ws + WS_Z), (bf16*)(ws + WS_KF), (bf16*)(ws + WS_VF), EPS}), (const bf16*)(ws + WS_Z) + (ZC_CKV >> 5) * 512, ws + WS_WUKV, 1024, KVRANK, NZ, false, true));
     __syncthreads();
-    if (!p1_first) { PH(4, gla::pass1(C, lds_raw)); }
-    SEAM(4);
+    if (!p1_first) { PH(4, gla::pass1(C, lds_raw, p1s, p1d, p1e)); }
+    const bool split4 = IN(4) && IN(5) && !DUPL(31);
+    if (split4) {
+        asm volatile("s_waitcnt vmcnt(0)" ::: "memory");
+        __syncthreads();
+        if (threadIdx.x < 256) {
+            if (threadIdx.x == 0) {
+                unsigned* sb = (unsigned*)(ws + WS_CTL) + 14400;
+                __builtin_amdgcn_s_waitcnt(0);
+                unsigned nloc = bar.st[0], nx = bar.st[1];
+                if (nloc == 0u) { xcd_barrier_complete(bar.bar, bar.x, nloc, nx); bar.st[0] = nloc; bar.st[1] = nx; }
+                const unsigned old = xb_add(&sb[64 * bar.x], 1u);
+                if (old + 1u == nloc) {
+                    __builtin_amdgcn_fence(__ATOMIC_RELEASE, "agent");
+                    asm volatile("s_waitcnt vmcnt(0)" ::: "memory");
+                    (void)xb_add(&sb[1024], 1u);
+                }
+                asm volatile("buffer_inv sc1" ::: "memory");
+                XB_SPIN(xb_ld(&sb[1024]) < nx, bar.bar);
+                asm volatile("s_waitcnt vmcnt(0)" ::: "memory");
+                MISC[16] = 1u;
+            }
+            while (MISC[16] == 0u) __builtin_amdgcn_s_sleep(1);
+        }
+    } else SEAM(4);
     PH(5, (gla_scan(C), p0_late_weights(C, lds)));
-    SEAM(5);
+    const bool split5 = IN(5) && IN(6) && IN(7) && !DUPL(31);
+    if (split5) {
+        asm volatile("s_waitcnt vmcnt(0)" ::: "memory");
+        __syncthreads();
+        if (threadIdx.x == 0) {
+            unsigned* sb = (unsigned*)(ws + WS_CTL) + 13312;
+            __builtin_amdgcn_s_waitcnt(0);
+            unsigned nloc = bar.st[0], nx = bar.st[1];
+            if (nloc == 0u) { xcd_barrier_complete(bar.bar, bar.x, nloc, nx); bar.st[0] = nloc; bar.st[1] = nx; }
+            const unsigned old = xb_add(&sb[64 * bar.x], 1u);
+            if (old + 1u == nloc) {
+                __builtin_amdgcn_fence(__ATOMIC_RELEASE, "agent");
+                asm volatile("s_waitcnt vmcnt(0)" ::: "memory");
+                (void)xb_add(&sb[1024], 1u);
+            }
+            asm volatile("buffer_inv sc1" ::: "memory");
+        }
+    } else SEAM(5);
     PH(6, att::attn_phase(C, (char*)lds_raw));
+    if (split5) {
+        __syncthreads();
+        if (threadIdx.x == 0) {
+            unsigned* sb = (unsigned*)(ws + WS_CTL) + 13312;
+            const unsigned nx = bar.st[1];
+            XB_SPIN(xb_ld(&sb[1024]) < nx, bar.bar);
+            asm volatile("s_waitcnt vmcnt(0)" ::: "memory");
+        }
+        __syncthreads();
+    }
     PH(7, gla::pass2(C, lds_raw));
     SEAM(7);
     PH(8, GEMM_PH2(EpiOutProjG, ({C.x, C.out, (bf16*)(ws + WS_A), (float*)(ws + WS_SSQ)}), ws + WS_B, ws + WS_WO, DM, DM, DM, true, true));
@@ -1024,8 +1238,27 @@
                 rtab[idx] = __builtin_amdgcn_rsqf(((s4[0] + s4[1]) + (s4[2] + s4[3])) * (1.0f / DM) + EPS); } }
         __syncthreads();
     }
+    if (IN(9)) {
+        const int slot = ((int)blockIdx.x >> 3) & 31;
+        for (int i = 0; i < slot; ++i) __builtin_amdgcn_s_sleep(3);
+        __syncthreads();
+    }
     PH(9, GEMM_PH2(EpiUpG, ({(const PG8_LAS float*)(L3 + 131072 + 1024), (bf16*)(ws + WS_H)}), ws + WS_A, ws + WS_WUP, DFF, DM, DM, true, true));
-    SEAM(9);
+    if (IN(9) && IN(10)) {
+        if (args.grp_ok) {
+            asm volatile("s_waitcnt vmcnt(0)" ::: "memory");
+            __syncthreads();
+            if (threadIdx.x == 0) {
+                pg8::StaticOrder Sg; Sg.init(M, DM, (int)gridDim.x, (int)blockIdx.x); pg8::Unit ug; (void)Sg.next(0, ug);
+                unsigned* gc = (unsigned*)(ws + WS_CTL) + 10240 + ug.pm * 16;
+                (void)xb_add(gc, 1u);
+                asm volatile("buffer_inv sc1" ::: "memory");
+                XB_SPIN(xb_ld(gc) < 4u, bar.bar);
+                asm volatile("s_waitcnt vmcnt(0)" ::: "memory");
+            }
+            __syncthreads();
+        } else xcd_barrier(bar);
+    }
     PH(10, GEMM_PH2(EpiDownG, ({(const bf16*)(ws + WS_A), C.out}), ws + WS_H, ws + WS_WDN, DM, DFF, DFF, true, true));
 
 #undef IN
@@ -1053,6 +1286,17 @@
     if (MK_SINGLE) {
         if (hipMemsetAsync((char*)d_ws + WS_CTL, 0, CTL_ZERO_BYTES, stream) != hipSuccess) { fprintf(stderr, "kernel_launch: memset failed\n"); return; }
         a.ph_lo = 0; a.ph_hi = NPHASE;
+        {
+            int ok = 1; int cnt[64] = {0};
+            for (int c = 0; c < grid && ok; ++c) { pg8::StaticOrder Su, Sd; Su.init(M, DFF, grid, c); Sd.init(M, DM, grid, c); pg8::Unit ud, uu, u2;
+                if (!Sd.next(0, ud) || Sd.next(1, u2) || ud.pm < 0 || ud.pm >= 64) { ok = 0; break; }
+                cnt[ud.pm]++;
+                for (int i = 0; Su.next(i, uu); ++i) if (uu.pm != ud.pm) { ok = 0; break; }
+                pg8::StaticOrder Sz; Sz.init(M, NZ, grid, c); for (int i = 0; Sz.next(i, uu); ++i) if (uu.pm != ud.pm) { ok = 0; break; }
+                if (ud.pn < 0 || ud.pn >= GH) ok = 0; }
+            if (BATCH * GH * NCH != 4 * grid) ok = 0;
+            for (int t = 0; t < 64 && ok; ++t) if (cnt[t] != 4) ok = 0;
+            a.grp_ok = ok; }
         hipLaunchKernelGGL(fwd_mega, dim3(grid), dim3(NT), LDS_BYTES, stream, a);
         if (DUPL(23)) { (void)hipMemsetAsync((char*)d_ws + WS_CTL, 0, CTL_ZERO_BYTES, stream); hipLaunchKernelGGL(fwd_mega, dim3(grid), dim3(NT), LDS_BYTES, stream, a); }
     } else {
```

Measured after the change: 578.9 us. -8.9%, faster.
